# Performance work log

Hardware: AMD Instinct MI355X
Metric: run time of the kernel (lower is better)

The kernel has to match this reference:

```python
"""Hybrid parallel-head-group backbone (4 layers) for a diffusion / flow-matching generator over latent tokens.

Inputs:  x (BATCH, SEQ, D_MODEL) noisy latent tokens on a flattened grid of width GRID_W,
         c (BATCH, D_MODEL) per-sample conditioning vector, ctx (BATCH, CTX_LEN, D_MODEL) context tokens,
         c_ctx (D_MODEL,) learned modulation vector for context tokens, plus per-layer parameters (stacked on axis 0).
Output:  (BATCH, SEQ, D_MODEL) final-RMSNorm latent stream.
Each layer: adaLN-modulated RMSNorm -> one combined input projection whose columns are partitioned into four
head groups (bidirectional S5 SSM + GLU | bidirectional mLSTM | differential attention with 2-D axial rotary |
bidirectional GLA) -> concat -> one output projection -> gated residual; then adaLN RMSNorm -> squared-ReLU MLP ->
gated residual. Context tokens share all weights, are modulated by c_ctx and read only context; latent tokens read
context + latent (attention: one softmax over [context keys ; latent keys]; recurrences start from the final
context state of the same direction).
"""
import math
import numpy as np
import jax
import jax.numpy as jnp
from jax import lax

D_MODEL = 1024
BATCH = 2
SEQ = 16384
DEPTH = 4

CTX_LEN = 256
GRID_W = 64
N_MIXERS = 4
GROUP_W = D_MODEL // N_MIXERS
D_FF = 4 * D_MODEL
NORM_EPS = 1e-6

S5_CH = 16
S5_GROUPS = GROUP_W // S5_CH
S5_STATE = 64
S5_DT_MIN = 1e-3
S5_DT_MAX = 1e-1

ML_HEADS = 4
ML_DH = GROUP_W // ML_HEADS
ML_CHUNK = 128
ML_CONV = 3

DA_HEADS = 4
DA_DQK = GROUP_W // (2 * DA_HEADS)
DA_DV = 2 * DA_DQK
Q_BLOCK = 128
ROPE_BASE = 10000.0

GLA_HEADS = 4
GLA_DK = GROUP_W // (2 * GLA_HEADS)
GLA_DV = GROUP_W // GLA_HEADS
GLA_RANK = 16
GLA_TAU = 16.0
GLA_CHUNK = 16

IN_WIDTHS = (
    GROUP_W,
    GROUP_W, GROUP_W, GROUP_W, GROUP_W, 4 * ML_HEADS,
    GROUP_W, GROUP_W, GROUP_W,
    GLA_HEADS * GLA_DK, GLA_HEADS * GLA_DK, GROUP_W, GROUP_W, 2 * GLA_RANK,
)
IN_DIM = sum(IN_WIDTHS)


F32 = jnp.float32


def rms_norm(x, g):
    xf = x.astype(F32)
    y = xf * lax.rsqrt(jnp.mean(xf * xf, axis=-1, keepdims=True) + NORM_EPS)
    return y * g.astype(F32)


def split_cols(z):
    idx = np.cumsum(IN_WIDTHS)[:-1].tolist()
    return jnp.split(z, idx, axis=-1)


def to_heads(t, n_heads, dh):
    return t.astype(F32).reshape(t.shape[0], t.shape[1], n_heads, dh).transpose(0, 2, 1, 3)


def merge_heads(t):
    b, h, l, d = t.shape
    return t.transpose(0, 2, 1, 3).reshape(b, l, h * d)


def rev(t, d, axis):
    return jnp.flip(t, axis=axis) if d == 1 else t


def short_conv(x, w, b):
    pad = w.shape[0] // 2
    y = lax.conv_general_dilated(x, w[:, None, :].astype(x.dtype), window_strides=(1,), padding=[(pad, pad)],
                                 dimension_numbers=('NWC', 'WIO', 'NWC'), feature_group_count=x.shape[-1])
    return y + b


def axial_rope(n_tok, dim):
    rows = n_tok // GRID_W
    row = jnp.repeat(jnp.arange(rows, dtype=F32), GRID_W)
    col = jnp.tile(jnp.arange(GRID_W, dtype=F32), rows)
    n_freq = dim // 4
    inv = ROPE_BASE ** (-jnp.arange(n_freq, dtype=F32) / n_freq)
    ang = jnp.concatenate([row[:, None] * inv, col[:, None] * inv], axis=-1)
    return jnp.cos(ang), jnp.sin(ang)


def apply_rope(x, cos, sin):
    c = cos[None, :, None, None, :]
    s = sin[None, :, None, None, :]
    x1, x2 = x[..., 0::2], x[..., 1::2]
    return jnp.stack([x1 * c - x2 * s, x1 * s + x2 * c], axis=-1).reshape(x.shape)


def s5_discretize(lam_re, lam_im, log_step, b_re, b_im):
    lam_re, lam_im = lam_re.astype(F32), lam_im.astype(F32)
    b_re, b_im = b_re.astype(F32), b_im.astype(F32)
    dt = jnp.exp(log_step.astype(F32))[:, None]
    mag = jnp.exp(lam_re * dt)
    lb_re, lb_im = mag * jnp.cos(lam_im * dt), mag * jnp.sin(lam_im * dt)
    den = lam_re * lam_re + lam_im * lam_im
    fr = ((lb_re - 1.0) * lam_re + lb_im * lam_im) / den
    fi = (lb_im * lam_re - (lb_re - 1.0) * lam_im) / den
    bb_re = fr[..., None] * b_re - fi[..., None] * b_im
    bb_im = fr[..., None] * b_im + fi[..., None] * b_re
    return lb_re, lb_im, bb_re, bb_im


def complex_linear_combine(e1, e2):
    a1r, a1i, b1r, b1i = e1
    a2r, a2i, b2r, b2i = e2
    return (a2r * a1r - a2i * a1i, a2r * a1i + a2i * a1r,
            a2r * b1r - a2i * b1i + b2r, a2r * b1i + a2i * b1r + b2i)


def s5_scan(u, lb_re, lb_im, bb_re, bb_im, h0_re, h0_im):
    bu_re = jnp.einsum('blgh,gph->blgp', u, bb_re)
    bu_im = jnp.einsum('blgh,gph->blgp', u, bb_im)
    bu_re = bu_re.at[:, 0].add(lb_re * h0_re - lb_im * h0_im)
    bu_im = bu_im.at[:, 0].add(lb_re * h0_im + lb_im * h0_re)
    a_re = jnp.broadcast_to(lb_re, bu_re.shape)
    a_im = jnp.broadcast_to(lb_im, bu_im.shape)
    _, _, h_re, h_im = lax.associative_scan(complex_linear_combine, (a_re, a_im, bu_re, bu_im), axis=1)
    return h_re, h_im


def s5_readout(h_re, h_im, c_re, c_im):
    return (jnp.einsum('blgp,ghp->blgh', h_re, c_re.astype(F32))
            - jnp.einsum('blgp,ghp->blgh', h_im, c_im.astype(F32)))


def s5_direction(u_ctx, u_lat, lam_re, lam_im, log_step, b_re, b_im, c_re, c_im, d, need_ctx):
    lb_re, lb_im, bb_re, bb_im = s5_discretize(lam_re, lam_im, log_step, b_re, b_im)
    uc, ul = rev(u_ctx, d, 1), rev(u_lat, d, 1)
    zero = jnp.zeros((uc.shape[0], S5_GROUPS, S5_STATE), F32)
    hc_re, hc_im = s5_scan(uc, lb_re, lb_im, bb_re, bb_im, zero, zero)
    hl_re, hl_im = s5_scan(ul, lb_re, lb_im, bb_re, bb_im, hc_re[:, -1], hc_im[:, -1])
    y_lat = rev(s5_readout(hl_re, hl_im, c_re, c_im), d, 1)
    y_ctx = rev(s5_readout(hc_re, hc_im, c_re, c_im), d, 1) if need_ctx else None
    return y_ctx, y_lat


def s5_mixer(u_ctx, u_lat, p, need_ctx):
    def grouped(u):
        return u.astype(F32).reshape(u.shape[0], u.shape[1], S5_GROUPS, S5_CH)
    uc, ul = grouped(u_ctx), grouped(u_lat)
    outs = [s5_direction(uc, ul, p['s5_lam_re'][d], p['s5_lam_im'][d], p['s5_log_step'][d],
                         p['s5_b_re'][d], p['s5_b_im'][d], p['s5_c_re'][d], p['s5_c_im'][d], d, need_ctx)
            for d in range(2)]
    d_skip = p['s5_d'].reshape(S5_GROUPS, S5_CH)

    def glu(y, u):
        y = (y + d_skip * u).reshape(u.shape[0], u.shape[1], GROUP_W)
        g = jax.nn.gelu(y)
        return g * jax.nn.sigmoid(g @ p['s5_glu_w'] + p['s5_glu_b'])

    y_lat = glu(outs[0][1] + outs[1][1], ul)
    y_ctx = glu(outs[0][0] + outs[1][0], uc) if need_ctx else None
    return y_ctx, y_lat


def mlstm_chunked(q, k, v, ig, lf, state, chunk, need_out):
    '''q, k, v: (B, H, L, D); ig = log input gate, lf = log forget gate: (B, H, L).
    state = (C (B,H,D,D), n (B,H,D), m (B,H)) with true memory C * exp(m), n * exp(m).'''
    bsz, nh, n_tok, dh = q.shape
    nc = n_tok // chunk
    qc = q.reshape(bsz, nh, nc, chunk, dh)
    kc = k.reshape(bsz, nh, nc, chunk, dh)
    vc = v.reshape(bsz, nh, nc, chunk, dh)
    igc = ig.reshape(bsz, nh, nc, chunk)
    bcum = jnp.cumsum(lf.reshape(bsz, nh, nc, chunk), axis=-1)
    btot = bcum[..., -1]
    w = btot[..., None] - bcum + igc
    g = jnp.max(w, axis=-1)
    e = jnp.exp(w - g[..., None])
    c_chunk = jnp.einsum('bhcs,bhcsv,bhcsk->bhcvk', e, vc, kc)
    n_chunk = jnp.einsum('bhcs,bhcsk->bhck', e, kc)

    def step(carry, inp):
        c_st, n_st, m_st = carry
        bt, gt, ct, nt = inp
        m_new = jnp.maximum(bt + m_st, gt)
        a = jnp.exp(bt + m_st - m_new)
        s = jnp.exp(gt - m_new)
        c_new = a[..., None, None] * c_st + s[..., None, None] * ct
        n_new = a[..., None] * n_st + s[..., None] * nt
        return (c_new, n_new, m_new), (c_st, n_st, m_st)

    mv = lambda t: jnp.moveaxis(t, 2, 0)
    final, (c_prev, n_prev, m_prev) = lax.scan(step, state, (mv(btot), mv(g), mv(c_chunk), mv(n_chunk)))
    if not need_out:
        return None, final
    c_prev = jnp.moveaxis(c_prev, 0, 2)
    n_prev = jnp.moveaxis(n_prev, 0, 2)
    m_prev = jnp.moveaxis(m_prev, 0, 2)

    lower = jnp.tril(jnp.ones((chunk, chunk), bool))
    dmat = jnp.where(lower, bcum[..., :, None] - bcum[..., None, :] + igc[..., None, :], -jnp.inf)
    inter = bcum + m_prev[..., None]
    m_t = jnp.maximum(inter, jnp.max(dmat, axis=-1))
    sc = jnp.einsum('bhctd,bhcsd->bhcts', qc, kc) * jnp.exp(dmat - m_t[..., None])
    a_int = jnp.exp(inter - m_t)
    num = (jnp.einsum('bhcts,bhcsv->bhctv', sc, vc)
           + a_int[..., None] * jnp.einsum('bhcvk,bhctk->bhctv', c_prev, qc))
    den = jnp.sum(sc, axis=-1) + a_int * jnp.einsum('bhck,bhctk->bhct', n_prev, qc)
    h = num / jnp.maximum(jnp.abs(den), jnp.exp(-m_t))[..., None]
    return h.reshape(bsz, nh, n_tok, dh), final


def mlstm_prep(q_in, k_in, v, gates, p):
    bsz, n_tok = q_in.shape[:2]
    qk = jax.nn.silu(short_conv(jnp.concatenate([q_in, k_in], axis=-1).astype(F32), p['ml_conv_w'], p['ml_conv_b']))
    q, k = jnp.split(qk, 2, axis=-1)
    gt = (gates + p['ml_gate_b']).astype(F32).reshape(bsz, n_tok, 4, ML_HEADS).transpose(0, 2, 3, 1)
    ig = gt[:, 0::2]
    lf = jax.nn.log_sigmoid(gt[:, 1::2])
    return (to_heads(q, ML_HEADS, ML_DH), to_heads(k, ML_HEADS, ML_DH) * ML_DH ** -0.5,
            to_heads(v, ML_HEADS, ML_DH), ig, lf)


def mlstm_mixer(zc, zl, p, need_ctx):
    cq, ck, cv, cig, clf = mlstm_prep(zc[0], zc[1], zc[2], zc[4], p)
    lq, lk, lv, lig, llf = mlstm_prep(zl[0], zl[1], zl[2], zl[4], p)
    bsz = lq.shape[0]
    zero = (jnp.zeros((bsz, ML_HEADS, ML_DH, ML_DH), F32), jnp.zeros((bsz, ML_HEADS, ML_DH), F32),
            jnp.zeros((bsz, ML_HEADS), F32))
    h_lat, h_ctx = 0.0, 0.0
    for d in range(2):
        hc, st = mlstm_chunked(rev(cq, d, 2), rev(ck, d, 2), rev(cv, d, 2), rev(cig[:, d], d, 2),
                               rev(clf[:, d], d, 2), zero, ML_CHUNK, need_ctx)
        hl, _ = mlstm_chunked(rev(lq, d, 2), rev(lk, d, 2), rev(lv, d, 2), rev(lig[:, d], d, 2),
                              rev(llf[:, d], d, 2), st, ML_CHUNK, True)
        h_lat = h_lat + rev(hl, d, 2)
        if need_ctx:
            h_ctx = h_ctx + rev(hc, d, 2)
    gain = p['ml_norm_g'].reshape(ML_HEADS, 1, ML_DH)

    def finish(h, o):
        return jax.nn.sigmoid(o.astype(F32)) * merge_heads(rms_norm(h, gain))

    y_ctx = finish(h_ctx, zc[3]) if need_ctx else None
    return y_ctx, finish(h_lat, zl[3])


def diff_attention_mixer(zc, zl, p, layer_idx, need_ctx):
    def heads_qk(t):
        return t.astype(F32).reshape(t.shape[0], t.shape[1], DA_HEADS, 2, DA_DQK)

    def heads_v(t):
        return t.astype(F32).reshape(t.shape[0], t.shape[1], DA_HEADS, DA_DV)

    scale = DA_DQK ** -0.5
    bsz, n_tok = zl[0].shape[:2]
    cos, sin = axial_rope(n_tok, DA_DQK)
    ql = apply_rope(heads_qk(zl[0]), cos, sin) * scale
    kl = apply_rope(heads_qk(zl[1]), cos, sin)
    vl = heads_v(zl[2])
    qc, kc, vc = heads_qk(zc[0]) * scale, heads_qk(zc[1]), heads_v(zc[2])
    lam_init = 0.8 - 0.6 * math.exp(-0.3 * layer_idx)
    lp = p['da_lam'].astype(F32)
    lam = jnp.exp(jnp.sum(lp[0] * lp[1])) - jnp.exp(jnp.sum(lp[2] * lp[3])) + lam_init
    k_all = jnp.concatenate([kc, kl], axis=1)
    v_all = jnp.concatenate([vc, vl], axis=1)

    def attend(qb, keys, vals):
        s = jnp.einsum('bqhmd,bkhmd->bhmqk', qb, keys)
        pr = jax.nn.softmax(s, axis=-1)
        w = pr[:, :, 0] - lam * pr[:, :, 1]
        return jnp.einsum('bhqk,bkhv->bqhv', w, vals)

    nb = n_tok // Q_BLOCK
    qblocks = jnp.moveaxis(ql.reshape(bsz, nb, Q_BLOCK, DA_HEADS, 2, DA_DQK), 1, 0)
    o_l = lax.map(lambda qb: attend(qb, k_all, v_all), qblocks)
    o_l = jnp.moveaxis(o_l, 0, 1).reshape(bsz, n_tok, DA_HEADS, DA_DV)

    def finish(o):
        o = rms_norm(o, p['da_norm_g']) * (1.0 - lam_init)
        return o.reshape(o.shape[0], o.shape[1], GROUP_W)

    y_ctx = finish(attend(qc, kc, vc)) if need_ctx else None
    return y_ctx, finish(o_l)


def gla_chunked(q, k, v, la, s0, chunk, need_out):
    '''q, k, la (log alpha): (B, H, L, K); v: (B, H, L, V); s0: (B, H, K, V).
    S_t = diag(alpha_t) S_{t-1} + k_t^T v_t,  o_t = q_t S_t.'''
    bsz, nh, n_tok, dk = q.shape
    dv = v.shape[-1]
    nc = n_tok // chunk
    qc = q.reshape(bsz, nh, nc, chunk, dk)
    kc = k.reshape(bsz, nh, nc, chunk, dk)
    vc = v.reshape(bsz, nh, nc, chunk, dv)
    bcum = jnp.cumsum(la.reshape(bsz, nh, nc, chunk, dk), axis=3)
    btot = bcum[:, :, :, -1]
    s_chunk = jnp.einsum('bhctk,bhctv->bhckv', kc * jnp.exp(btot[:, :, :, None] - bcum), vc)

    def step(s, inp):
        dec, sc = inp
        return jnp.exp(dec)[..., None] * s + sc, s

    s_final, s_prev = lax.scan(step, s0, (jnp.moveaxis(btot, 2, 0), jnp.moveaxis(s_chunk, 2, 0)))
    if not need_out:
        return None, s_final
    s_prev = jnp.moveaxis(s_prev, 0, 2)
    o_inter = jnp.einsum('bhctk,bhckv->bhctv', qc * jnp.exp(bcum), s_prev)
    lower = jnp.tril(jnp.ones((chunk, chunk), bool))[:, :, None]
    decay = jnp.exp(jnp.where(lower, bcum[:, :, :, :, None, :] - bcum[:, :, :, None, :, :], -jnp.inf))
    att = jnp.einsum('bhctk,bhcsk,bhctsk->bhcts', qc, kc, decay)
    o = o_inter + jnp.einsum('bhcts,bhcsv->bhctv', att, vc)
    return o.reshape(bsz, nh, n_tok, dv), s_final


def gla_prep(q, k, v, a_lr, p):
    bsz, n_tok = q.shape[:2]
    a_lr = a_lr.astype(F32).reshape(bsz, n_tok, 2, GLA_RANK)
    la = jax.nn.log_sigmoid(jnp.einsum('bldr,drk->bldk', a_lr, p['gla_alpha_w']) + p['gla_alpha_b']) / GLA_TAU
    la = la.reshape(bsz, n_tok, 2, GLA_HEADS, GLA_DK).transpose(2, 0, 3, 1, 4)
    return (to_heads(q, GLA_HEADS, GLA_DK) * GLA_DK ** -0.5, to_heads(k, GLA_HEADS, GLA_DK),
            to_heads(v, GLA_HEADS, GLA_DV), la)


def gla_mixer(zc, zl, p, need_ctx):
    cq, ck, cv, cla = gla_prep(zc[0], zc[1], zc[2], zc[4], p)
    lq, lk, lv, lla = gla_prep(zl[0], zl[1], zl[2], zl[4], p)
    zero = jnp.zeros((lq.shape[0], GLA_HEADS, GLA_DK, GLA_DV), F32)
    o_lat, o_ctx = 0.0, 0.0
    for d in range(2):
        oc, st = gla_chunked(rev(cq, d, 2), rev(ck, d, 2), rev(cv, d, 2), rev(cla[d], d, 2), zero, GLA_CHUNK, need_ctx)
        ol, _ = gla_chunked(rev(lq, d, 2), rev(lk, d, 2), rev(lv, d, 2), rev(lla[d], d, 2), st, GLA_CHUNK, True)
        o_lat = o_lat + rev(ol, d, 2)
        if need_ctx:
            o_ctx = o_ctx + rev(oc, d, 2)

    def finish(o, r):
        return merge_heads(rms_norm(o, p['gla_norm_g'])) * jax.nn.silu(r.astype(F32))

    y_ctx = finish(o_ctx, zc[3]) if need_ctx else None
    return y_ctx, finish(o_lat, zl[3])


def sq_relu_mlp(h, w1, w2):
    return jnp.square(jax.nn.relu(h @ w1)) @ w2


def hybrid_layer(x_lat, x_ctx, mod_lat, mod_ctx, p, layer_idx, need_ctx):
    sh1, sc1, g1, sh2, sc2, g2 = jnp.split(mod_lat[:, None, :], 6, axis=-1)
    csh1, csc1, cg1, csh2, csc2, cg2 = jnp.split(mod_ctx, 6, axis=-1)
    hl = rms_norm(x_lat, p['norm1_g']) * (1.0 + sc1) + sh1
    hc = rms_norm(x_ctx, p['norm1_g']) * (1.0 + csc1) + csh1
    zl = split_cols(hl @ p['w_in'])
    zc = split_cols(hc @ p['w_in'])
    s5 = s5_mixer(zc[0], zl[0], p, need_ctx)
    ml = mlstm_mixer(zc[1:6], zl[1:6], p, need_ctx)
    da = diff_attention_mixer(zc[6:9], zl[6:9], p, layer_idx, need_ctx)
    gl = gla_mixer(zc[9:14], zl[9:14], p, need_ctx)
    mix_l = jnp.concatenate([s5[1], ml[1], da[1], gl[1]], axis=-1) @ p['w_out']
    x_lat = x_lat + g1 * mix_l
    hl2 = rms_norm(x_lat, p['norm2_g']) * (1.0 + sc2) + sh2
    x_lat = x_lat + g2 * sq_relu_mlp(hl2, p['mlp_w1'], p['mlp_w2'])
    if need_ctx:
        mix_c = jnp.concatenate([s5[0], ml[0], da[0], gl[0]], axis=-1) @ p['w_out']
        x_ctx = x_ctx + cg1 * mix_c
        hc2 = rms_norm(x_ctx, p['norm2_g']) * (1.0 + csc2) + csh2
        x_ctx = x_ctx + cg2 * sq_relu_mlp(hc2, p['mlp_w1'], p['mlp_w2'])
    return x_lat, x_ctx


def setup_inputs(seed: int = 0) -> dict:
    key = jax.random.key(seed)
    ks = list(jax.random.split(key, 40))
    cnt = [0]

    def nk():
        cnt[0] += 1
        return ks[cnt[0] - 1]

    def nrm(shape, scale):
        return jax.random.normal(nk(), shape, F32) * scale

    L = DEPTH
    G, P = S5_GROUPS, S5_STATE
    f_bias = jnp.linspace(3.0, 6.0, ML_HEADS, dtype=F32)
    log_dt = (jax.random.uniform(nk(), (L, 2, G), F32) * (math.log(S5_DT_MAX) - math.log(S5_DT_MIN))
              + math.log(S5_DT_MIN))
    return {
        'x': nrm((BATCH, SEQ, D_MODEL), 1.0),
        'c': nrm((BATCH, D_MODEL), 1.0),
        'ctx': nrm((BATCH, CTX_LEN, D_MODEL), 1.0),
        'c_ctx': nrm((D_MODEL,), 1.0),
        'ada_w': nrm((L, D_MODEL, 6 * D_MODEL), 0.5 * D_MODEL ** -0.5),
        'ada_b': nrm((L, 6 * D_MODEL), 0.02),
        'norm1_g': 1.0 + nrm((L, D_MODEL), 0.02),
        'norm2_g': 1.0 + nrm((L, D_MODEL), 0.02),
        'w_in': nrm((L, D_MODEL, IN_DIM), D_MODEL ** -0.5),
        's5_lam_re': -0.5 + nrm((L, 2, G, P), 0.01),
        's5_lam_im': math.pi * jnp.arange(P, dtype=F32) + nrm((L, 2, G, P), 0.01),
        's5_log_step': log_dt,
        's5_b_re': nrm((L, 2, G, P, S5_CH), (2 * S5_CH) ** -0.5),
        's5_b_im': nrm((L, 2, G, P, S5_CH), (2 * S5_CH) ** -0.5),
        's5_c_re': nrm((L, 2, G, S5_CH, P), P ** -0.5),
        's5_c_im': nrm((L, 2, G, S5_CH, P), P ** -0.5),
        's5_d': nrm((L, GROUP_W), 1.0),
        's5_glu_w': nrm((L, GROUP_W, GROUP_W), GROUP_W ** -0.5),
        's5_glu_b': nrm((L, GROUP_W), 0.02),
        'ml_conv_w': nrm((L, ML_CONV, 2 * GROUP_W), ML_CONV ** -0.5),
        'ml_conv_b': nrm((L, 2 * GROUP_W), 0.02),
        'ml_gate_b': jnp.concatenate([nrm((L, ML_HEADS), 0.1), f_bias + nrm((L, ML_HEADS), 0.1),
                                      nrm((L, ML_HEADS), 0.1), f_bias + nrm((L, ML_HEADS), 0.1)], axis=-1),
        'ml_norm_g': 1.0 + nrm((L, GROUP_W), 0.02),
        'da_lam': nrm((L, 4, DA_DQK), 0.1),
        'da_norm_g': 1.0 + nrm((L, DA_DV), 0.02),
        'gla_alpha_w': nrm((L, 2, GLA_RANK, GLA_HEADS * GLA_DK), GLA_RANK ** -0.5),
        'gla_alpha_b': nrm((L, 2, GLA_HEADS * GLA_DK), 0.1),
        'gla_norm_g': 1.0 + nrm((L, GLA_DV), 0.02),
        'w_out': nrm((L, D_MODEL, D_MODEL), D_MODEL ** -0.5),
        'mlp_w1': nrm((L, D_MODEL, D_FF), D_MODEL ** -0.5),
        'mlp_w2': nrm((L, D_FF, D_MODEL), D_FF ** -0.5),
        'final_norm_g': 1.0 + nrm((D_MODEL,), 0.02),
    }


def reference(x, c, ctx, c_ctx, ada_w, ada_b, norm1_g, norm2_g, w_in, s5_lam_re, s5_lam_im, s5_log_step,
              s5_b_re, s5_b_im, s5_c_re, s5_c_im, s5_d, s5_glu_w, s5_glu_b, ml_conv_w, ml_conv_b, ml_gate_b,
              ml_norm_g, da_lam, da_norm_g, gla_alpha_w, gla_alpha_b, gla_norm_g, w_out, mlp_w1, mlp_w2,
              final_norm_g):
    x_lat, x_ctx = x, ctx
    for l in range(DEPTH):
        p = dict(norm1_g=norm1_g[l], norm2_g=norm2_g[l], w_in=w_in[l],
                 s5_lam_re=s5_lam_re[l], s5_lam_im=s5_lam_im[l], s5_log_step=s5_log_step[l],
                 s5_b_re=s5_b_re[l], s5_b_im=s5_b_im[l], s5_c_re=s5_c_re[l], s5_c_im=s5_c_im[l],
                 s5_d=s5_d[l], s5_glu_w=s5_glu_w[l], s5_glu_b=s5_glu_b[l],
                 ml_conv_w=ml_conv_w[l], ml_conv_b=ml_conv_b[l], ml_gate_b=ml_gate_b[l], ml_norm_g=ml_norm_g[l],
                 da_lam=da_lam[l], da_norm_g=da_norm_g[l],
                 gla_alpha_w=gla_alpha_w[l], gla_alpha_b=gla_alpha_b[l], gla_norm_g=gla_norm_g[l],
                 w_out=w_out[l], mlp_w1=mlp_w1[l], mlp_w2=mlp_w2[l])
        mod_lat = jax.nn.silu(c) @ ada_w[l] + ada_b[l]
        mod_ctx = jax.nn.silu(c_ctx) @ ada_w[l] + ada_b[l]
        x_lat, x_ctx = hybrid_layer(x_lat, x_ctx, mod_lat, mod_ctx, p, l, l < DEPTH - 1)
    return rms_norm(x_lat, final_norm_g)
```

## Files before the change

### kernel.hip

```cpp
#include <hip/hip_runtime.h>
#include <hip/hip_cooperative_groups.h>
#include <stdint.h>
#include <stdio.h>
namespace cg = cooperative_groups;

#ifndef MEGA
#define MEGA 1
#endif

#define NT 256
typedef unsigned short ushort_t;
using bf16x8 = __attribute__((ext_vector_type(8))) short;
using f32x4 = __attribute__((ext_vector_type(4))) float;
using f32x16 = __attribute__((ext_vector_type(16))) float;

constexpr int B_ = 2, SEQ = 16384, CTX = 256, TOK = SEQ + CTX, NTOK = B_ * TOK, DM = 1024, DEPTH = 4;
constexpr int IND = 2864, INDP = 2944, DFF = 4096, NCH = 130;
constexpr int MLST_SZ = 4224;
constexpr int GLST_SZ = 2112;
constexpr int SMEM_BYTES = 66 * 1024;

constexpr int ZC_S5U = 0, ZC_MLQ = 256, ZC_MLK = 512, ZC_MLV = 768, ZC_MLO = 1024, ZC_MLG = 1280;
constexpr int ZC_DAQ = 1296, ZC_DAK = 1552, ZC_DAV = 1808;
constexpr int ZC_GLQ = 2064, ZC_GLK = 2192, ZC_GLV = 2320, ZC_GLR = 2576, ZC_GLA = 2832;

struct Params {
  const float *x, *c, *ctx, *c_ctx, *ada_w, *ada_b, *norm1_g, *norm2_g, *w_in, *s5_lam_re, *s5_lam_im, *s5_log_step,
      *s5_b_re, *s5_b_im, *s5_c_re, *s5_c_im, *s5_d, *s5_glu_w, *s5_glu_b, *ml_conv_w, *ml_conv_b, *ml_gate_b,
      *ml_norm_g, *da_lam, *da_norm_g, *gla_alpha_w, *gla_alpha_b, *gla_norm_g, *w_out, *mlp_w1, *mlp_w2, *final_norm_g;
  float* out;
  float* xres;
  ushort_t* z;
  ushort_t* mix;
  ushort_t* hidden;
  ushort_t *wt_in, *wt_out, *w1t, *w2t, *glut;
  ushort_t* mlqk;
  ushort_t* s5g;
  float* mlst;
  float* mod;
  ushort_t* h;
  float* alpha;
  float* gates;
  float* s5st;
  float* glast;
  ushort_t* vt;
};

__device__ __forceinline__ int ltid() { int t = threadIdx.x; asm volatile("" : "+v"(t)); return t; }
__device__ __forceinline__ int launder_s(int x) { asm volatile("" : "+s"(x)); return x; }
__device__ __forceinline__ float bf2f(ushort_t u) { return __uint_as_float(((unsigned)u) << 16); }
__device__ __forceinline__ ushort_t f2bf(float f) {
  unsigned u = __float_as_uint(f);
  u += 0x7fffu + ((u >> 16) & 1u);
  return (ushort_t)(u >> 16);
}
__device__ __forceinline__ unsigned pack2(float a, float b) {
  typedef __bf16 bf2_t __attribute__((ext_vector_type(2)));
  typedef float f2_t __attribute__((ext_vector_type(2)));
  f2_t v = {a, b};
  return __builtin_bit_cast(unsigned, __builtin_convertvector(v, bf2_t));
}
__device__ __forceinline__ float wave_sum(float v) {
#pragma unroll
  for (int o = 32; o; o >>= 1) v += __shfl_xor(v, o);
  return v;
}
__device__ __forceinline__ float sigmoidf_(float x) { return 1.f / (1.f + __expf(-x)); }
__device__ __forceinline__ float logsigmoidf_(float x) { return fminf(x, 0.f) - log1pf(__expf(-fabsf(x))); }
__device__ __forceinline__ void unpack8(uint4 v, float* f) {
  f[0] = __uint_as_float(v.x << 16); f[1] = __uint_as_float(v.x & 0xffff0000u);
  f[2] = __uint_as_float(v.y << 16); f[3] = __uint_as_float(v.y & 0xffff0000u);
  f[4] = __uint_as_float(v.z << 16); f[5] = __uint_as_float(v.z & 0xffff0000u);
  f[6] = __uint_as_float(v.w << 16); f[7] = __uint_as_float(v.w & 0xffff0000u);
}
__device__ __forceinline__ int dir_chunk(int d, int c) { return d == 0 ? c : (c < 2 ? 1 - c : 131 - c); }

__device__ void phase_init(const Params& P, int bid, int nblk, char* smem) {
  const int tid = ltid();
  size_t total4 = (size_t)NTOK * 256;
  for (size_t i = (size_t)bid * NT + tid; i < total4; i += (size_t)nblk * NT) {
    int r = (int)(i >> 8), c4 = (int)(i & 255);
    int b = r / TOK, t = r % TOK;
    const float4* src = (t < CTX) ? (const float4*)(P.ctx + ((size_t)(b * CTX + t)) * DM)
                                  : (const float4*)(P.x + ((size_t)(b * SEQ + t - CTX)) * DM);
    ((float4*)P.xres)[i] = src[c4];
  }
  float* sv = (float*)smem;
  float* red = sv + 3072;
  for (int i = tid; i < 3072; i += NT) {
    int row = i >> 10, k = i & 1023;
    float v = (row < 2) ? P.c[row * DM + k] : P.c_ctx[k];
    sv[i] = v / (1.f + expf(-v));
  }
  __syncthreads();
  for (int item = bid; item < 4 * 96; item += nblk) {
    int l = item / 96, cgp = item % 96;
    int jj = tid & 63, kq = tid >> 6;
    int col = cgp * 64 + jj;
    const float* w = P.ada_w + (size_t)l * DM * 6144 + col;
    float a0 = 0, a1 = 0, a2 = 0;
    for (int k = kq * 256; k < kq * 256 + 256; ++k) {
      float wv = w[(size_t)k * 6144];
      a0 += sv[k] * wv; a1 += sv[1024 + k] * wv; a2 += sv[2048 + k] * wv;
    }
    red[(kq * 3 + 0) * 64 + jj] = a0; red[(kq * 3 + 1) * 64 + jj] = a1; red[(kq * 3 + 2) * 64 + jj] = a2;
    __syncthreads();
    if (tid < 192) {
      int row = tid >> 6;
      float s = red[(0 * 3 + row) * 64 + jj] + red[(1 * 3 + row) * 64 + jj] + red[(2 * 3 + row) * 64 + jj] +
                red[(3 * 3 + row) * 64 + jj] + P.ada_b[l * 6144 + col];
      P.mod[(l * 3 + row) * 6144 + col] = s;
    }
    __syncthreads();
  }
}

__device__ void conv_tile(const float* __restrict__ W, int Nsrc, int K, ushort_t* Wt, int kt, int nt, int Nvalid, float* tile) {
  const int tid = ltid();
#pragma unroll
  for (int p = 0; p < 4; ++p) {
    int kk = p * 16 + (tid >> 4), nn = (tid & 15) * 4;
    int n = nt * 64 + nn;
    float4 v = make_float4(0, 0, 0, 0);
    if (n < Nvalid) v = *(const float4*)(W + (size_t)(kt * 64 + kk) * Nsrc + n);
    tile[kk * 65 + nn + 0] = v.x; tile[kk * 65 + nn + 1] = v.y; tile[kk * 65 + nn + 2] = v.z; tile[kk * 65 + nn + 3] = v.w;
  }
  __syncthreads();
#pragma unroll
  for (int p = 0; p < 4; ++p) {
    int nn = p * 16 + (tid >> 4), kk = (tid & 15) * 4;
    uint2 o;
    o.x = pack2(tile[(kk + 0) * 65 + nn], tile[(kk + 1) * 65 + nn]);
    o.y = pack2(tile[(kk + 2) * 65 + nn], tile[(kk + 3) * 65 + nn]);
    *(uint2*)(Wt + (size_t)(nt * 64 + nn) * K + kt * 64 + kk) = o;
  }
  __syncthreads();
}
__device__ void phase_convw(const Params& P, int l, int bid, int nblk, char* smem) {
  float* tile = (float*)smem;
  const int n0 = 16 * 46, n1 = n0 + 256, n2 = n1 + 1024, n3 = n2 + 1024, n4 = n3 + 16;
  for (int it = bid; it < n4; it += nblk) {
    if (it < n0) conv_tile(P.w_in + (size_t)l * DM * IND, IND, DM, P.wt_in, it / 46, it % 46, IND, tile);
    else if (it < n1) { int i = it - n0; conv_tile(P.w_out + (size_t)l * DM * DM, DM, DM, P.wt_out, i / 16, i % 16, DM, tile); }
    else if (it < n2) { int i = it - n1; conv_tile(P.mlp_w1 + (size_t)l * DM * DFF, DFF, DM, P.w1t, i / 64, i % 64, DFF, tile); }
    else if (it < n3) { int i = it - n2; conv_tile(P.mlp_w2 + (size_t)l * DFF * DM, DM, DFF, P.w2t, i / 16, i % 16, DM, tile); }
    else { int i = it - n3; conv_tile(P.s5_glu_w + (size_t)l * 256 * 256, 256, 256, P.glut, i / 4, i % 4, 256, tile); }
  }
}

__device__ void phase_norm(const Params& P, int l, int which, int bid, int nblk) {
  const int wid = ltid() >> 6, lane = ltid() & 63;
  const float* g = (which == 0 ? P.norm1_g : P.norm2_g) + l * DM;
  const int shoff = which == 0 ? 0 : 3072, scoff = shoff + 1024;
  for (int r = bid * 4 + wid; r < NTOK; r += nblk * 4) {
    int b = r / TOK, t = r % TOK;
    int mrow = (t < CTX) ? 2 : b;
    const float* md = P.mod + (l * 3 + mrow) * 6144;
    const float4* xr = (const float4*)(P.xres + (size_t)r * DM);
    float4 v[4];
    float ss = 0;
#pragma unroll
    for (int i = 0; i < 4; ++i) {
      v[i] = xr[lane + 64 * i];
      ss += v[i].x * v[i].x + v[i].y * v[i].y + v[i].z * v[i].z + v[i].w * v[i].w;
    }
    ss = wave_sum(ss);
    float rstd = rsqrtf(ss * (1.f / DM) + 1e-6f);
#pragma unroll
    for (int i = 0; i < 4; ++i) {
      int col = (lane + 64 * i) * 4;
      float4 gg = *(const float4*)(g + col);
      float4 sc = *(const float4*)(md + scoff + col);
      float4 sh = *(const float4*)(md + shoff + col);
      float y0 = v[i].x * rstd * gg.x * (1.f + sc.x) + sh.x;
      float y1 = v[i].y * rstd * gg.y * (1.f + sc.y) + sh.y;
      float y2 = v[i].z * rstd * gg.z * (1.f + sc.z) + sh.z;
      float y3 = v[i].w * rstd * gg.w * (1.f + sc.w) + sh.w;
      uint2 o; o.x = pack2(y0, y1); o.y = pack2(y2, y3);
      *(uint2*)(P.h + (size_t)r * DM + col) = o;
    }
  }
}

enum { G_ZIN = 0, G_GLU = 1, G_WOUT = 2, G_W1 = 3, G_W2 = 4 };
template <int MODE>
__device__ void gemm_phase(const Params& P, int l, const ushort_t* A, const ushort_t* Bt, int K, int ntn, int bid, int nblk, char* smem) {
  ushort_t* As = (ushort_t*)smem;
  ushort_t* Bs = As + 128 * 72;
  const int tid = ltid(), wid = tid >> 6, lane = tid & 63, fr = lane & 15, fq = lane >> 4, wr = wid >> 1, wc = wid & 1;
  const int ntiles = (NTOK / 128) * ntn;
  const int nk = K / 64;
  for (int tile = bid; tile < ntiles; tile += nblk) {
    const int mt = tile / ntn, nt = tile % ntn;
    const int row0 = mt * 128, col0 = nt * 128;
    f32x4 acc[4][4];
#pragma unroll
    for (int m = 0; m < 4; ++m)
#pragma unroll
      for (int n = 0; n < 4; ++n) acc[m][n] = f32x4{0.f, 0.f, 0.f, 0.f};
    const ushort_t* Ag = A + (size_t)row0 * K;
    const ushort_t* Bg = Bt + (size_t)col0 * K;
    const int lrr = tid >> 3, lck = tid & 7;
    const ushort_t* Ap = Ag + (size_t)lrr * K + lck * 8;
    const ushort_t* Bp = Bg + (size_t)lrr * K + lck * 8;
    const size_t rs32 = (size_t)32 * K;
    uint4 ra0 = *(const uint4*)(Ap), ra1 = *(const uint4*)(Ap + rs32), ra2 = *(const uint4*)(Ap + 2 * rs32), ra3 = *(const uint4*)(Ap + 3 * rs32);
    uint4 rb0 = *(const uint4*)(Bp), rb1 = *(const uint4*)(Bp + rs32), rb2 = *(const uint4*)(Bp + 2 * rs32), rb3 = *(const uint4*)(Bp + 3 * rs32);
    ushort_t* Asw = As + lrr * 72 + lck * 8;
    ushort_t* Bsw = Bs + lrr * 72 + lck * 8;
    for (int kt = 0; kt < nk; ++kt) {
      *(uint4*)(Asw) = ra0; *(uint4*)(Asw + 32 * 72) = ra1; *(uint4*)(Asw + 64 * 72) = ra2; *(uint4*)(Asw + 96 * 72) = ra3;
      *(uint4*)(Bsw) = rb0; *(uint4*)(Bsw + 32 * 72) = rb1; *(uint4*)(Bsw + 64 * 72) = rb2; *(uint4*)(Bsw + 96 * 72) = rb3;
      __syncthreads();
      if (kt + 1 < nk) {
        const int ko = (kt + 1) * 64;
        ra0 = *(const uint4*)(Ap + ko); ra1 = *(const uint4*)(Ap + rs32 + ko); ra2 = *(const uint4*)(Ap + 2 * rs32 + ko); ra3 = *(const uint4*)(Ap + 3 * rs32 + ko);
        rb0 = *(const uint4*)(Bp + ko); rb1 = *(const uint4*)(Bp + rs32 + ko); rb2 = *(const uint4*)(Bp + 2 * rs32 + ko); rb3 = *(const uint4*)(Bp + 3 * rs32 + ko);
      }
#pragma unroll
      for (int ks = 0; ks < 2; ++ks) {
        bf16x8 a[4], b[4];
#pragma unroll
        for (int m = 0; m < 4; ++m) a[m] = *(const bf16x8*)(As + (wr * 64 + m * 16 + fr) * 72 + ks * 32 + fq * 8);
#pragma unroll
        for (int n = 0; n < 4; ++n) b[n] = *(const bf16x8*)(Bs + (wc * 64 + n * 16 + fr) * 72 + ks * 32 + fq * 8);
#pragma unroll
        for (int m = 0; m < 4; ++m)
#pragma unroll
          for (int n = 0; n < 4; ++n) acc[m][n] = __builtin_amdgcn_mfma_f32_16x16x32_bf16(a[m], b[n], acc[m][n], 0, 0, 0);
      }
      __syncthreads();
    }
#pragma unroll
    for (int m = 0; m < 4; ++m) {
#pragma unroll
      for (int j = 0; j < 4; ++j) {
        const int row = row0 + wr * 64 + m * 16 + fq * 4 + j;
        int mrow = 0;
        if (MODE == G_WOUT || MODE == G_W2) { int b = row / TOK, t = row % TOK; mrow = (t < CTX) ? 2 : b; }
#pragma unroll
        for (int n = 0; n < 4; ++n) {
          const int col = col0 + wc * 64 + n * 16 + fr;
          const float v = acc[m][n][j];
          if (MODE == G_ZIN) {
            if (col < IND) {
              P.z[(size_t)row * IND + col] = f2bf(v);
              if (col >= ZC_MLG && col < ZC_MLG + 16) P.gates[(size_t)row * 48 + col - ZC_MLG] = v;
              else if (col >= ZC_GLA) P.gates[(size_t)row * 48 + 16 + col - ZC_GLA] = v;
            }
          } else if (MODE == G_GLU) {
            float g = bf2f(P.s5g[(size_t)row * 256 + col]);
            float val = v + P.s5_glu_b[l * 256 + col];
            P.mix[(size_t)row * DM + col] = f2bf(g * sigmoidf_(val));
          } else if (MODE == G_WOUT) {
            float gate = P.mod[(l * 3 + mrow) * 6144 + 2048 + col];
            P.xres[(size_t)row * DM + col] += gate * v;
          } else if (MODE == G_W1) {
            float rl = fmaxf(v, 0.f);
            P.hidden[(size_t)row * DFF + col] = f2bf(rl * rl);
          } else {
            float gate = P.mod[(l * 3 + mrow) * 6144 + 5120 + col];
            P.xres[(size_t)row * DM + col] += gate * v;
          }
        }
      }
    }
  }
}

__device__ void phase_prep(const Params& P, int l, int bid, int nblk) {
  const size_t gtid = (size_t)bid * NT + ltid(), gstride = (size_t)nblk * NT;
  for (size_t idx = gtid; idx < (size_t)NTOK * 512; idx += gstride) {
    int r = (int)(idx >> 9), c = (int)(idx & 511);
    int t = r % TOK;
    const float* cw = P.ml_conv_w + (size_t)l * 3 * 512;
    float x0 = bf2f(P.z[(size_t)r * IND + ZC_MLQ + c]);
    float y = cw[512 + c] * x0 + P.ml_conv_b[l * 512 + c];
    if (t != 0 && t != CTX) y += cw[c] * bf2f(P.z[(size_t)(r - 1) * IND + ZC_MLQ + c]);
    if (t != CTX - 1 && t != TOK - 1) y += cw[1024 + c] * bf2f(P.z[(size_t)(r + 1) * IND + ZC_MLQ + c]);
    float s = y * sigmoidf_(y);
    if (c >= 256) s *= 0.125f;
    P.mlqk[(size_t)r * 512 + c] = f2bf(s);
  }
  for (size_t idx = gtid; idx < (size_t)NTOK * 256; idx += gstride) {
    int r = (int)(idx >> 8), dk = (int)(idx & 255);
    int d = dk >> 7, kk = dk & 127;
    const float* W = P.gla_alpha_w + ((size_t)(l * 2 + d) * 16) * 128 + kk;
    const float* a = P.gates + (size_t)r * 48 + 16 + d * 16;
    float v = P.gla_alpha_b[(l * 2 + d) * 128 + kk];
#pragma unroll
    for (int rr = 0; rr < 16; ++rr) v += a[rr] * W[rr * 128];
    float la = logsigmoidf_(v) * (1.f / 16.f);
    P.alpha[(size_t)r * 256 + dk] = __expf(la);
  }
  const float qscale = 0.17677669529663687f;
  for (size_t idx = gtid; idx < (size_t)NTOK * 256; idx += gstride) {
    int r = (int)(idx >> 8), rem = (int)(idx & 255);
    int which = rem >> 7, hm = (rem >> 4) & 7, i = rem & 15;
    int t = r % TOK;
    unsigned* p = (unsigned*)(P.z + (size_t)r * IND + (which ? ZC_DAK : ZC_DAQ) + hm * 32 + 2 * i);
    unsigned u = *p;
    float x1 = __uint_as_float(u << 16), x2 = __uint_as_float(u & 0xffff0000u);
    float o1 = x1, o2 = x2;
    if (t >= CTX) {
      int tl = t - CTX;
      float posv = (i < 8) ? (float)(tl >> 6) : (float)(tl & 63);
      float inv = powf(10000.f, -(float)(i & 7) * 0.125f);
      float ang = posv * inv;
      float cs = cosf(ang), sn = sinf(ang);
      o1 = x1 * cs - x2 * sn;
      o2 = x1 * sn + x2 * cs;
    }
    if (!which) { o1 *= qscale; o2 *= qscale; }
    *p = pack2(o1, o2);
  }
}

struct S5Par { float lbr, lbi; float bbr[16], bbi[16]; };
__device__ __forceinline__ void s5_params(const Params& P, int l, int d, int g, int p, S5Par& q) {
  int gi = (l * 2 + d) * 16 + g, idx = gi * 64 + p;
  float lre = P.s5_lam_re[idx], lim = P.s5_lam_im[idx];
  float dt = expf(P.s5_log_step[gi]);
  float mag = expf(lre * dt);
  q.lbr = mag * cosf(lim * dt); q.lbi = mag * sinf(lim * dt);
  float den = lre * lre + lim * lim;
  float fr_ = ((q.lbr - 1.f) * lre + q.lbi * lim) / den;
  float fi_ = (q.lbi * lre - (q.lbr - 1.f) * lim) / den;
#pragma unroll
  for (int h = 0; h < 16; ++h) {
    float br = P.s5_b_re[(size_t)idx * 16 + h], bi = P.s5_b_im[(size_t)idx * 16 + h];
    q.bbr[h] = fr_ * br - fi_ * bi;
    q.bbi[h] = fr_ * bi + fi_ * br;
  }
}
__device__ __forceinline__ void s5_stage_u(const Params& P, int b, int g, int j, int d, int lane, ushort_t* us) {
#pragma unroll
  for (int q = 0; q < 2; ++q) {
    int s = lane * 2 + q;
    int nl = d == 0 ? s : 127 - s;
    const uint4* src = (const uint4*)(P.z + (size_t)(b * TOK + j * 128 + nl) * IND + ZC_S5U + g * 16);
    uint4 v0 = src[0], v1 = src[1];
    *(uint4*)(us + s * 16) = v0;
    *(uint4*)(us + s * 16 + 8) = v1;
  }
}
__device__ void phase_s5_p1(const Params& P, int l, int bid, int nblk, char* smem) {
  const int wid = ltid() >> 6, lane = ltid() & 63;
  ushort_t* us = (ushort_t*)smem + wid * 2048;
  const int nitems = B_ * 2 * 16 * NCH;
  for (int base = bid * 4; base < nitems; base += nblk * 4) {
    int item = base + wid;
    int c = item % NCH, g = (item / NCH) % 16, d = (item / (NCH * 16)) % 2, b = item / (NCH * 32);
    int j = dir_chunk(d, c);
    S5Par q;
    s5_params(P, l, d, g, lane, q);
    __syncthreads();
    s5_stage_u(P, b, g, j, d, lane, us);
    __syncthreads();
    float hr = 0.f, hi = 0.f;
    for (int s = 0; s < 128; ++s) {
      float u[16];
      unpack8(*(const uint4*)(us + s * 16), u);
      unpack8(*(const uint4*)(us + s * 16 + 8), u + 8);
      float bur = 0.f, bui = 0.f;
#pragma unroll
      for (int h = 0; h < 16; ++h) { bur += q.bbr[h] * u[h]; bui += q.bbi[h] * u[h]; }
      float nr = q.lbr * hr - q.lbi * hi + bur;
      float ni = q.lbr * hi + q.lbi * hr + bui;
      hr = nr; hi = ni;
    }
    float2* st = (float2*)(P.s5st + (size_t)item * 128);
    st[lane] = make_float2(hr, hi);
  }
}
__device__ void phase_s5_p2(const Params& P, int l, int bid, int nblk) {
  const int wid = ltid() >> 6, lane = ltid() & 63;
  for (int it = bid * 4 + wid; it < B_ * 2 * 16; it += nblk * 4) {
    int g = it % 16, d = (it / 16) % 2;
    int gi = (l * 2 + d) * 16 + g, idx = gi * 64 + lane;
    float lre = P.s5_lam_re[idx], lim = P.s5_lam_im[idx];
    float dt = expf(P.s5_log_step[gi]);
    float mag = expf(lre * dt);
    float ar = mag * cosf(lim * dt), ai = mag * sinf(lim * dt);
#pragma unroll
    for (int i = 0; i < 7; ++i) { float nr = ar * ar - ai * ai, ni = 2.f * ar * ai; ar = nr; ai = ni; }
    float cr = 0.f, ci = 0.f;
    float2* st = (float2*)(P.s5st + (size_t)it * NCH * 128);
    for (int c0 = 0; c0 < NCH; c0 += 10) {
      float2 x[10];
#pragma unroll
      for (int i = 0; i < 10; ++i) x[i] = st[(c0 + i) * 64 + lane];
#pragma unroll
      for (int i = 0; i < 10; ++i) {
        st[(c0 + i) * 64 + lane] = make_float2(cr, ci);
        float nr = ar * cr - ai * ci + x[i].x;
        float ni = ar * ci + ai * cr + x[i].y;
        cr = nr; ci = ni;
      }
    }
  }
}
template <int DIR>
__device__ __forceinline__ void s5_p3_dir(const Params& P, int l, int b, int g, int j, int lane, ushort_t* us, ushort_t* hs, float* ys) {
  const int fr = lane & 15, fq = lane >> 4;
  const int c = dir_chunk(DIR, j);
  S5Par q;
  s5_params(P, l, DIR, g, lane, q);
  bf16x8 cb[4];
  {
    const float* cre = P.s5_c_re + ((size_t)((l * 2 + DIR) * 16 + g) * 16 + fr) * 64;
    const float* cim = P.s5_c_im + ((size_t)((l * 2 + DIR) * 16 + g) * 16 + fr) * 64;
#pragma unroll
    for (int ks = 0; ks < 4; ++ks) {
#pragma unroll
      for (int e = 0; e < 8; ++e) {
        int k = ks * 32 + fq * 8 + e, p = k >> 1;
        float v = (e & 1) ? -cim[p] : cre[p];
        cb[ks][e] = (short)f2bf(v);
      }
    }
  }
  float2 st = ((const float2*)(P.s5st + (size_t)(((b * 2 + DIR) * 16 + g) * NCH + c) * 128))[lane];
  float hr = st.x, hi = st.y;
  __syncthreads();
  s5_stage_u(P, b, g, j, DIR, lane, us);
  __syncthreads();
  const int col = g * 16 + fr;
  const float dsk = P.s5_d[l * 256 + col];
#pragma unroll 1
  for (int sbi = 0; sbi < 8; ++sbi) {
    const int nsb = DIR == 0 ? sbi : 7 - sbi;
    for (int tii = 0; tii < 16; ++tii) {
      const int s = sbi * 16 + tii;
      const int tin = DIR == 0 ? tii : 15 - tii;
      float u[16];
      unpack8(*(const uint4*)(us + s * 16), u);
      unpack8(*(const uint4*)(us + s * 16 + 8), u + 8);
      float bur = 0.f, bui = 0.f;
#pragma unroll
      for (int h = 0; h < 16; ++h) { bur += q.bbr[h] * u[h]; bui += q.bbi[h] * u[h]; }
      float nr = q.lbr * hr - q.lbi * hi + bur;
      float ni = q.lbr * hi + q.lbi * hr + bui;
      hr = nr; hi = ni;
      *(unsigned*)(hs + tin * 136 + 2 * lane) = pack2(hr, hi);
    }
    __syncthreads();
    f32x4 acc = f32x4{0.f, 0.f, 0.f, 0.f};
#pragma unroll
    for (int ks = 0; ks < 4; ++ks) {
      bf16x8 a = *(const bf16x8*)(hs + fr * 136 + ks * 32 + fq * 8);
      acc = __builtin_amdgcn_mfma_f32_16x16x32_bf16(a, cb[ks], acc, 0, 0, 0);
    }
    if (DIR == 0) {
#pragma unroll
      for (int jx = 0; jx < 4; ++jx) ys[(nsb * 16 + fq * 4 + jx) * 16 + fr] = acc[jx];
    } else {
#pragma unroll
      for (int jx = 0; jx < 4; ++jx) {
        const int tl = nsb * 16 + fq * 4 + jx;
        const size_t r = (size_t)(b * TOK + j * 128 + tl);
        float uval = bf2f(P.z[r * IND + ZC_S5U + col]);
        float y = acc[jx] + ys[tl * 16 + fr] + dsk * uval;
        float t3 = 0.7978845608028654f * (y + 0.044715f * y * y * y);
        float gl = 0.5f * y * (1.f + tanhf(t3));
        P.s5g[r * 256 + col] = f2bf(gl);
      }
    }
    __syncthreads();
  }
}
__device__ void phase_s5_p3(const Params& P, int l, int bid, int nblk, char* smem) {
  const int wid = ltid() >> 6, lane = ltid() & 63;
  ushort_t* us = (ushort_t*)smem + wid * 2048;
  ushort_t* hs = (ushort_t*)smem + 4 * 2048 + wid * (16 * 136);
  float* ys = (float*)(smem + 16384 + 17408) + wid * 2048;
  const int nitems = B_ * 16 * NCH;
  for (int base = bid * 4; base < nitems; base += nblk * 4) {
    int item = base + wid;
    int j = item % NCH, g = (item / NCH) % 16, b = item / (NCH * 16);
    s5_p3_dir<0>(P, l, b, g, j, lane, us, hs, ys);
    s5_p3_dir<1>(P, l, b, g, j, lane, us, hs, ys);
  }
}

__device__ __forceinline__ void ml_stage(const Params& P, int l, int b, int h, int d, int j, int sb, int lane, float* ks, float* qs,
                                         float* vs, float* gs, bool need_q) {
  const int ti = lane >> 2, part = lane & 3;
  const int sl = sb * 16 + ti;
  const int nl = d == 0 ? sl : 127 - sl;
  const size_t r = (size_t)(b * TOK + j * 128 + nl);
  float f[16];
  {
    const uint4* src = (const uint4*)(P.mlqk + r * 512 + 256 + h * 64 + part * 16);
    unpack8(src[0], f); unpack8(src[1], f + 8);
    float4* dst = (float4*)(ks + ti * 64 + part * 16);
    dst[0] = make_float4(f[0], f[1], f[2], f[3]); dst[1] = make_float4(f[4], f[5], f[6], f[7]);
    dst[2] = make_float4(f[8], f[9], f[10], f[11]); dst[3] = make_float4(f[12], f[13], f[14], f[15]);
  }
  if (need_q) {
    const uint4* src = (const uint4*)(P.mlqk + r * 512 + h * 64 + part * 16);
    unpack8(src[0], f); unpack8(src[1], f + 8);
    float4* dst = (float4*)(qs + ti * 64 + part * 16);
    dst[0] = make_float4(f[0], f[1], f[2], f[3]); dst[1] = make_float4(f[4], f[5], f[6], f[7]);
    dst[2] = make_float4(f[8], f[9], f[10], f[11]); dst[3] = make_float4(f[12], f[13], f[14], f[15]);
  }
  {
    const uint4* src = (const uint4*)(P.z + r * IND + ZC_MLV + h * 64 + part * 16);
    unpack8(src[0], f); unpack8(src[1], f + 8);
    float4* dst = (float4*)(vs + ti * 64 + part * 16);
    dst[0] = make_float4(f[0], f[1], f[2], f[3]); dst[1] = make_float4(f[4], f[5], f[6], f[7]);
    dst[2] = make_float4(f[8], f[9], f[10], f[11]); dst[3] = make_float4(f[12], f[13], f[14], f[15]);
  }
  if (part == 0) {
    float ig = P.gates[r * 48 + (2 * d) * 4 + h] + P.ml_gate_b[l * 16 + (2 * d) * 4 + h];
    float fp = P.gates[r * 48 + (2 * d + 1) * 4 + h] + P.ml_gate_b[l * 16 + (2 * d + 1) * 4 + h];
    gs[ti * 2] = ig;
    gs[ti * 2 + 1] = logsigmoidf_(fp);
  }
}
#define ML_WAVE_LDS (3 * 1024 + 32)
__device__ void phase_ml_p1(const Params& P, int l, int bid, int nblk, char* smem) {
  const int wid = ltid() >> 6, lane = ltid() & 63;
  float* ks = (float*)smem + wid * ML_WAVE_LDS;
  float* qs = ks + 1024; float* vs = qs + 1024; float* gs = vs + 1024;
  const int nitems = B_ * 4 * 2 * NCH;
  for (int base = bid * 4; base < nitems; base += nblk * 4) {
    int item = base + wid;
    int c = item % NCH, d = (item / NCH) % 2, h = (item / (NCH * 2)) % 4, b = item / (NCH * 8);
    int j = dir_chunk(d, c);
    float C[64];
#pragma unroll
    for (int k = 0; k < 64; ++k) C[k] = 0.f;
    float n = 0.f, m = -INFINITY, bsum = 0.f;
    for (int sb = 0; sb < 8; ++sb) {
      __syncthreads();
      ml_stage(P, l, b, h, d, j, sb, lane, ks, qs, vs, gs, false);
      __syncthreads();
      for (int ti = 0; ti < 16; ++ti) {
        float ig = gs[ti * 2], lf = gs[ti * 2 + 1];
        float vv = vs[ti * 64 + lane];
        float mn = fmaxf(lf + m, ig);
        float a = __expf(lf + m - mn), sc = __expf(ig - mn);
        m = mn; bsum += lf;
        float sv = sc * vv;
        const float4* k4 = (const float4*)(ks + ti * 64);
#pragma unroll
        for (int k = 0; k < 16; ++k) {
          float4 kv = k4[k];
          C[4 * k + 0] = a * C[4 * k + 0] + sv * kv.x; C[4 * k + 1] = a * C[4 * k + 1] + sv * kv.y;
          C[4 * k + 2] = a * C[4 * k + 2] + sv * kv.z; C[4 * k + 3] = a * C[4 * k + 3] + sv * kv.w;
        }
        n = a * n + sc * ks[ti * 64 + lane];
      }
    }
    float* st = P.mlst + (size_t)item * MLST_SZ;
#pragma unroll
    for (int k = 0; k < 64; ++k) st[k * 64 + lane] = C[k];
    st[4096 + lane] = n;
    if (lane == 0) { st[4160] = m; st[4161] = bsum; }
  }
}
__device__ void phase_ml_p2(const Params& P, int bid, int nblk) {
  const int wid = ltid() >> 6, lane = ltid() & 63;
  for (int it = bid * 4 + wid; it < 16 * 65; it += nblk * 4) {
    int bhd = it / 65, slab = it % 65;
    int e = slab * 64 + lane;
    float st = 0.f, m = 0.f;
    float* base = P.mlst + (size_t)bhd * NCH * MLST_SZ;
    for (int c0 = 0; c0 < NCH; c0 += 10) {
      float x[10], gt[10], bt[10];
#pragma unroll
      for (int i = 0; i < 10; ++i) {
        const float* pc = base + (size_t)(c0 + i) * MLST_SZ;
        x[i] = pc[e]; gt[i] = pc[4160]; bt[i] = pc[4161];
      }
#pragma unroll
      for (int i = 0; i < 10; ++i) {
        float* pc = base + (size_t)(c0 + i) * MLST_SZ;
        float mn = fmaxf(bt[i] + m, gt[i]);
        float a = __expf(bt[i] + m - mn), s = __expf(gt[i] - mn);
        pc[e] = st;
        st = a * st + s * x[i];
        if (slab == 0 && lane == 0) pc[4162] = m;
        m = mn;
      }
    }
  }
}
__device__ void phase_ml_p3(const Params& P, int l, int bid, int nblk, char* smem) {
  const int wid = ltid() >> 6, lane = ltid() & 63;
  float* ks = (float*)smem + wid * ML_WAVE_LDS;
  float* qs = ks + 1024; float* vs = qs + 1024; float* gs = vs + 1024;
  const int nitems = B_ * 4 * 2 * NCH;
  for (int base = bid * 4; base < nitems; base += nblk * 4) {
    int item = base + wid;
    int c = item % NCH, d = (item / NCH) % 2, h = (item / (NCH * 2)) % 4, b = item / (NCH * 8);
    int j = dir_chunk(d, c);
    const float* st = P.mlst + (size_t)item * MLST_SZ;
    float C[64];
#pragma unroll
    for (int k = 0; k < 64; ++k) C[k] = st[k * 64 + lane];
    float n = st[4096 + lane], m = st[4162];
    ushort_t* outp = d == 0 ? (P.mix + 256 + h * 64 + lane) : (P.z + ZC_MLQ + h * 64 + lane);
    const size_t ostride = d == 0 ? DM : IND;
    for (int sb = 0; sb < 8; ++sb) {
      __syncthreads();
      ml_stage(P, l, b, h, d, j, sb, lane, ks, qs, vs, gs, true);
      __syncthreads();
      for (int ti = 0; ti < 16; ++ti) {
        float ig = gs[ti * 2], lf = gs[ti * 2 + 1];
        float vv = vs[ti * 64 + lane];
        float mn = fmaxf(lf + m, ig);
        float a = __expf(lf + m - mn), sc = __expf(ig - mn);
        m = mn;
        float sv = sc * vv;
        const float4* k4 = (const float4*)(ks + ti * 64);
        const float4* q4 = (const float4*)(qs + ti * 64);
        float num0 = 0.f, num1 = 0.f, num2 = 0.f, num3 = 0.f;
#pragma unroll
        for (int k = 0; k < 16; ++k) {
          float4 kv = k4[k], qv = q4[k];
          C[4 * k + 0] = a * C[4 * k + 0] + sv * kv.x; C[4 * k + 1] = a * C[4 * k + 1] + sv * kv.y;
          C[4 * k + 2] = a * C[4 * k + 2] + sv * kv.z; C[4 * k + 3] = a * C[4 * k + 3] + sv * kv.w;
          num0 += C[4 * k + 0] * qv.x; num1 += C[4 * k + 1] * qv.y; num2 += C[4 * k + 2] * qv.z; num3 += C[4 * k + 3] * qv.w;
        }
        n = a * n + sc * ks[ti * 64 + lane];
        float den = wave_sum(n * qs[ti * 64 + lane]);
        float hv = ((num0 + num1) + (num2 + num3)) / fmaxf(fabsf(den), __expf(-m));
        int sl = sb * 16 + ti;
        int nl = d == 0 ? sl : 127 - sl;
        size_t r = (size_t)(b * TOK + j * 128 + nl);
        outp[r * ostride] = f2bf(hv);
      }
    }
  }
}

#define GL_WAVE_LDS (512 * 3 + 1024)
__device__ __forceinline__ void gl_stage(const Params& P, int b, int h, int d, int j, int sb, int lane, float* ks, float* qs,
                                         float* as, float* vs, bool need_q) {
  const int ti = lane >> 2, part = lane & 3;
  const int sl = sb * 16 + ti;
  const int nl = d == 0 ? sl : 127 - sl;
  const size_t r = (size_t)(b * TOK + j * 128 + nl);
  float f[16];
  {
    unpack8(*(const uint4*)(P.z + r * IND + ZC_GLK + h * 32 + part * 8), f);
    float4* dst = (float4*)(ks + ti * 32 + part * 8);
    dst[0] = make_float4(f[0], f[1], f[2], f[3]); dst[1] = make_float4(f[4], f[5], f[6], f[7]);
  }
  if (need_q) {
    const float qs_ = 0.17677669529663687f;
    unpack8(*(const uint4*)(P.z + r * IND + ZC_GLQ + h * 32 + part * 8), f);
    float4* dst = (float4*)(qs + ti * 32 + part * 8);
    dst[0] = make_float4(f[0] * qs_, f[1] * qs_, f[2] * qs_, f[3] * qs_);
    dst[1] = make_float4(f[4] * qs_, f[5] * qs_, f[6] * qs_, f[7] * qs_);
  }
  {
    const float4* src = (const float4*)(P.alpha + r * 256 + d * 128 + h * 32 + part * 8);
    float4* dst = (float4*)(as + ti * 32 + part * 8);
    dst[0] = src[0]; dst[1] = src[1];
  }
  {
    const uint4* src = (const uint4*)(P.z + r * IND + ZC_GLV + h * 64 + part * 16);
    unpack8(src[0], f); unpack8(src[1], f + 8);
    float4* dst = (float4*)(vs + ti * 64 + part * 16);
    dst[0] = make_float4(f[0], f[1], f[2], f[3]); dst[1] = make_float4(f[4], f[5], f[6], f[7]);
    dst[2] = make_float4(f[8], f[9], f[10], f[11]); dst[3] = make_float4(f[12], f[13], f[14], f[15]);
  }
}
__device__ void phase_gl_p1(const Params& P, int bid, int nblk, char* smem) {
  const int wid = ltid() >> 6, lane = ltid() & 63;
  float* ks = (float*)smem + wid * GL_WAVE_LDS;
  float* qs = ks + 512; float* as = qs + 512; float* vs = as + 512;
  const int nitems = B_ * 4 * 2 * NCH;
  for (int base = bid * 4; base < nitems; base += nblk * 4) {
    int item = base + wid;
    int c = item % NCH, d = (item / NCH) % 2, h = (item / (NCH * 2)) % 4, b = item / (NCH * 8);
    int j = dir_chunk(d, c);
    float S[32];
#pragma unroll
    for (int k = 0; k < 32; ++k) S[k] = 0.f;
    float ap = 1.f;
    for (int sb = 0; sb < 8; ++sb) {
      __syncthreads();
      gl_stage(P, b, h, d, j, sb, lane, ks, qs, as, vs, false);
      __syncthreads();
      for (int ti = 0; ti < 16; ++ti) {
        float vv = vs[ti * 64 + lane];
        const float4* k4 = (const float4*)(ks + ti * 32);
        const float4* a4 = (const float4*)(as + ti * 32);
#pragma unroll
        for (int k = 0; k < 8; ++k) {
          float4 kv = k4[k], av = a4[k];
          S[4 * k + 0] = av.x * S[4 * k + 0] + kv.x * vv; S[4 * k + 1] = av.y * S[4 * k + 1] + kv.y * vv;
          S[4 * k + 2] = av.z * S[4 * k + 2] + kv.z * vv; S[4 * k + 3] = av.w * S[4 * k + 3] + kv.w * vv;
        }
        ap *= as[ti * 32 + (lane & 31)];
      }
    }
    float* st = P.glast + (size_t)item * GLST_SZ;
#pragma unroll
    for (int k = 0; k < 32; ++k) st[k * 64 + lane] = S[k];
    if (lane < 32) st[2048 + lane] = ap;
  }
}
__device__ void phase_gl_p2(const Params& P, int bid, int nblk) {
  const int wid = ltid() >> 6, lane = ltid() & 63;
  for (int it = bid * 4 + wid; it < 16 * 32; it += nblk * 4) {
    int bhd = it / 32, slab = it % 32;
    int e = slab * 64 + lane;
    float st = 0.f;
    float* base = P.glast + (size_t)bhd * NCH * GLST_SZ;
    for (int c0 = 0; c0 < NCH; c0 += 10) {
      float x[10], A[10];
#pragma unroll
      for (int i = 0; i < 10; ++i) {
        const float* pc = base + (size_t)(c0 + i) * GLST_SZ;
        x[i] = pc[e]; A[i] = pc[2048 + slab];
      }
#pragma unroll
      for (int i = 0; i < 10; ++i) {
        float* pc = base + (size_t)(c0 + i) * GLST_SZ;
        pc[e] = st;
        st = A[i] * st + x[i];
      }
    }
  }
}
__device__ void phase_gl_p3(const Params& P, int bid, int nblk, char* smem) {
  const int wid = ltid() >> 6, lane = ltid() & 63;
  float* ks = (float*)smem + wid * GL_WAVE_LDS;
  float* qs = ks + 512; float* as = qs + 512; float* vs = as + 512;
  const int nitems = B_ * 4 * 2 * NCH;
  for (int base = bid * 4; base < nitems; base += nblk * 4) {
    int item = base + wid;
    int c = item % NCH, d = (item / NCH) % 2, h = (item / (NCH * 2)) % 4, b = item / (NCH * 8);
    int j = dir_chunk(d, c);
    const float* st = P.glast + (size_t)item * GLST_SZ;
    float S[32];
#pragma unroll
    for (int k = 0; k < 32; ++k) S[k] = st[k * 64 + lane];
    ushort_t* outp = d == 0 ? (P.mix + 768 + h * 64 + lane) : (P.z + ZC_MLK + h * 64 + lane);
    const size_t ostride = d == 0 ? DM : IND;
    for (int sb = 0; sb < 8; ++sb) {
      __syncthreads();
      gl_stage(P, b, h, d, j, sb, lane, ks, qs, as, vs, true);
      __syncthreads();
      for (int ti = 0; ti < 16; ++ti) {
        float vv = vs[ti * 64 + lane];
        const float4* k4 = (const float4*)(ks + ti * 32);
        const float4* a4 = (const float4*)(as + ti * 32);
        const float4* q4 = (const float4*)(qs + ti * 32);
        float o0 = 0.f, o1 = 0.f, o2 = 0.f, o3 = 0.f;
#pragma unroll
        for (int k = 0; k < 8; ++k) {
          float4 kv = k4[k], av = a4[k], qv = q4[k];
          S[4 * k + 0] = av.x * S[4 * k + 0] + kv.x * vv; S[4 * k + 1] = av.y * S[4 * k + 1] + kv.y * vv;
          S[4 * k + 2] = av.z * S[4 * k + 2] + kv.z * vv; S[4 * k + 3] = av.w * S[4 * k + 3] + kv.w * vv;
          o0 += qv.x * S[4 * k + 0]; o1 += qv.y * S[4 * k + 1]; o2 += qv.z * S[4 * k + 2]; o3 += qv.w * S[4 * k + 3];
        }
        int sl = sb * 16 + ti;
        int nl = d == 0 ? sl : 127 - sl;
        size_t r = (size_t)(b * TOK + j * 128 + nl);
        outp[r * ostride] = f2bf((o0 + o1) + (o2 + o3));
      }
    }
  }
}
__device__ void phase_finish(const Params& P, int l, int bid, int nblk) {
  const int wid = ltid() >> 6, lane = ltid() & 63;
  for (int it = bid * 4 + wid; it < NTOK * 2; it += nblk * 4) {
    const int r = it >> 1, which = it & 1;
    const int ch = lane * 4;
    ushort_t* mp = P.mix + (size_t)r * DM + (which ? 768 : 256) + ch;
    const ushort_t* zp = P.z + (size_t)r * IND + (which ? ZC_MLK : ZC_MLQ) + ch;
    uint2 a = *(const uint2*)mp, bb = *(const uint2*)zp;
    float v[4];
    v[0] = __uint_as_float(a.x << 16) + __uint_as_float(bb.x << 16);
    v[1] = __uint_as_float(a.x & 0xffff0000u) + __uint_as_float(bb.x & 0xffff0000u);
    v[2] = __uint_as_float(a.y << 16) + __uint_as_float(bb.y << 16);
    v[3] = __uint_as_float(a.y & 0xffff0000u) + __uint_as_float(bb.y & 0xffff0000u);
    float ss = v[0] * v[0] + v[1] * v[1] + v[2] * v[2] + v[3] * v[3];
    ss += __shfl_xor(ss, 1); ss += __shfl_xor(ss, 2); ss += __shfl_xor(ss, 4); ss += __shfl_xor(ss, 8);
    float rstd = rsqrtf(ss * (1.f / 64.f) + 1e-6f);
    uint2 gz = *(const uint2*)(P.z + (size_t)r * IND + (which ? ZC_GLR : ZC_MLO) + ch);
    float gt[4] = {__uint_as_float(gz.x << 16), __uint_as_float(gz.x & 0xffff0000u), __uint_as_float(gz.y << 16),
                   __uint_as_float(gz.y & 0xffff0000u)};
    float o[4];
#pragma unroll
    for (int i = 0; i < 4; ++i) {
      if (which == 0) {
        float gain = P.ml_norm_g[l * 256 + ch + i];
        o[i] = sigmoidf_(gt[i]) * (v[i] * rstd * gain);
      } else {
        float gain = P.gla_norm_g[l * 64 + ((ch + i) & 63)];
        o[i] = (v[i] * rstd * gain) * (gt[i] * sigmoidf_(gt[i]));
      }
    }
    uint2 ov; ov.x = pack2(o[0], o[1]); ov.y = pack2(o[2], o[3]);
    *(uint2*)mp = ov;
  }
}

__device__ void phase_vt(const Params& P, int bid, int nblk, char* smem) {
  ushort_t* tile = (ushort_t*)smem;
  const int tid = ltid();
  const int nitems = B_ * 4 * (TOK / 64);
  for (int it = bid; it < nitems; it += nblk) {
    const int tb = it % 260, head = (it / 260) % 4, b = it / 1040;
    __syncthreads();
#pragma unroll
    for (int i = 0; i < 2; ++i) {
      int id = tid + 256 * i, tok = id >> 3, vc = id & 7;
      uint4 v = *(const uint4*)(P.z + (size_t)(b * TOK + tb * 64 + tok) * IND + ZC_DAV + head * 64 + vc * 8);
      unsigned* d = (unsigned*)(tile + tok * 66 + vc * 8);
      d[0] = v.x; d[1] = v.y; d[2] = v.z; d[3] = v.w;
    }
    __syncthreads();
#pragma unroll
    for (int i = 0; i < 2; ++i) {
      int id = tid + 256 * i, v = id >> 3, tc = id & 7;
      unsigned w[4];
#pragma unroll
      for (int e = 0; e < 4; ++e)
        w[e] = (unsigned)tile[(tc * 8 + 2 * e) * 66 + v] | ((unsigned)tile[(tc * 8 + 2 * e + 1) * 66 + v] << 16);
      *(uint4*)(P.vt + (size_t)((b * 4 + head) * 64 + v) * TOK + tb * 64 + tc * 8) = make_uint4(w[0], w[1], w[2], w[3]);
    }
  }
}

__device__ void phase_attn(const Params& P, int l, int bid, int nblk, char* smem) {
  ushort_t* Ks = (ushort_t*)smem;
  ushort_t* Vt = Ks + 64 * 72;
  const int tid = ltid(), wid = tid >> 6, lane = tid & 63, r = lane & 31, h = lane >> 5;
  const float lam_init = 0.8f - 0.6f * expf(-0.3f * (float)l);
  float lam;
  {
    const float* lp = P.da_lam + l * 128;
    float s01 = 0.f, s23 = 0.f;
    for (int i = 0; i < 32; ++i) { s01 += lp[i] * lp[32 + i]; s23 += lp[64 + i] * lp[96 + i]; }
    lam = expf(s01) - expf(s23) + lam_init;
  }
  const float LOG2E = 1.4426950408889634f;
  const int nitems = 1024 + 16;
  const int srow = tid >> 3, sck = tid & 7;
  for (int item = bid; item < nitems; item += nblk) {
    int b, head, q0, nkeys;
    if (item < 1024) { int qb = item % 128; head = (item / 128) % 4; b = item / 512; q0 = CTX + qb * 128; nkeys = TOK; }
    else { int i2 = item - 1024; int qb = i2 % 2; head = (i2 / 2) % 4; b = i2 / 8; q0 = qb * 128; nkeys = CTX; }
    const size_t qrow = (size_t)(b * TOK + q0 + wid * 32 + r);
    bf16x8 Qf[2][2];
#pragma unroll
    for (int mp = 0; mp < 2; ++mp)
#pragma unroll
      for (int s = 0; s < 2; ++s) Qf[mp][s] = *(const bf16x8*)(P.z + qrow * IND + ZC_DAQ + head * 64 + mp * 32 + 16 * s + 8 * h);
    f32x16 O[2][2];
#pragma unroll
    for (int mp = 0; mp < 2; ++mp)
#pragma unroll
      for (int mt = 0; mt < 2; ++mt)
#pragma unroll
        for (int i = 0; i < 16; ++i) O[mp][mt][i] = 0.f;
    float m[2] = {-INFINITY, -INFINITY}, lsum[2] = {0.f, 0.f};
    const ushort_t* kbase = P.z + (size_t)(b * TOK) * IND + ZC_DAK + head * 64 + (size_t)srow * IND + sck * 8;
    const ushort_t* vbase = P.vt + (size_t)((b * 4 + head) * 64 + srow) * TOK + sck * 8;
    uint4 rk0 = *(const uint4*)(kbase), rk1 = *(const uint4*)(kbase + (size_t)32 * IND);
    uint4 rv0 = *(const uint4*)(vbase), rv1 = *(const uint4*)(vbase + (size_t)32 * TOK);
    const int ntile = nkeys / 64;
    for (int kt = 0; kt < ntile; ++kt) {
      __syncthreads();
      *(uint4*)(Ks + srow * 72 + sck * 8) = rk0; *(uint4*)(Ks + (srow + 32) * 72 + sck * 8) = rk1;
      *(uint4*)(Vt + srow * 72 + sck * 8) = rv0; *(uint4*)(Vt + (srow + 32) * 72 + sck * 8) = rv1;
      __syncthreads();
      if (kt + 1 < ntile) {
        const ushort_t* kp = kbase + (size_t)((kt + 1) * 64) * IND;
        const ushort_t* vp = vbase + (kt + 1) * 64;
        rk0 = *(const uint4*)(kp); rk1 = *(const uint4*)(kp + (size_t)32 * IND);
        rv0 = *(const uint4*)(vp); rv1 = *(const uint4*)(vp + (size_t)32 * TOK);
      }
#pragma unroll
      for (int kb = 0; kb < 2; ++kb) {
        bf16x8 Pf[2][2];
#pragma unroll
        for (int mp = 0; mp < 2; ++mp) {
          f32x16 S;
#pragma unroll
          for (int i = 0; i < 16; ++i) S[i] = 0.f;
#pragma unroll
          for (int s = 0; s < 2; ++s) {
            bf16x8 a = *(const bf16x8*)(Ks + (kb * 32 + r) * 72 + mp * 32 + 16 * s + 8 * h);
            S = __builtin_amdgcn_mfma_f32_32x32x16_bf16(a, Qf[mp][s], S, 0, 0, 0);
          }
          float mx = S[0];
#pragma unroll
          for (int i = 1; i < 16; ++i) mx = fmaxf(mx, S[i]);
          mx = fmaxf(mx, __shfl_xor(mx, 32)) * LOG2E;
          if (__any(mx > m[mp])) {
            float mn = fmaxf(m[mp], mx);
            float al = __builtin_amdgcn_exp2f(m[mp] - mn);
            m[mp] = mn;
            lsum[mp] *= al;
#pragma unroll
            for (int i = 0; i < 16; ++i) { O[mp][0][i] *= al; O[mp][1][i] *= al; }
          }
          float p[16];
          float ps = 0.f;
#pragma unroll
          for (int i = 0; i < 16; ++i) { p[i] = __builtin_amdgcn_exp2f(fmaf(S[i], LOG2E, -m[mp])); ps += p[i]; }
          lsum[mp] += ps;
#pragma unroll
          for (int s = 0; s < 2; ++s) {
            uint4 w;
            w.x = pack2(p[8 * s + 0], p[8 * s + 1]); w.y = pack2(p[8 * s + 2], p[8 * s + 3]);
            w.z = pack2(p[8 * s + 4], p[8 * s + 5]); w.w = pack2(p[8 * s + 6], p[8 * s + 7]);
            Pf[mp][s] = __builtin_bit_cast(bf16x8, w);
          }
        }
#pragma unroll
        for (int mt = 0; mt < 2; ++mt) {
#pragma unroll
          for (int s = 0; s < 2; ++s) {
            const ushort_t* vp = Vt + (mt * 32 + r) * 72 + kb * 32 + 16 * s + 4 * h;
            uint2 lo = *(const uint2*)(vp), hi = *(const uint2*)(vp + 8);
            bf16x8 a = __builtin_bit_cast(bf16x8, make_uint4(lo.x, lo.y, hi.x, hi.y));
            O[0][mt] = __builtin_amdgcn_mfma_f32_32x32x16_bf16(a, Pf[0][s], O[0][mt], 0, 0, 0);
            O[1][mt] = __builtin_amdgcn_mfma_f32_32x32x16_bf16(a, Pf[1][s], O[1][mt], 0, 0, 0);
          }
        }
      }
    }
    const float l0 = lsum[0] + __shfl_xor(lsum[0], 32), l1 = lsum[1] + __shfl_xor(lsum[1], 32);
    const float i0 = 1.f / l0, i1 = lam / l1;
    float ss = 0.f;
#pragma unroll
    for (int mt = 0; mt < 2; ++mt)
#pragma unroll
      for (int i = 0; i < 16; ++i) {
        float v = O[0][mt][i] * i0 - O[1][mt][i] * i1;
        O[0][mt][i] = v;
        ss += v * v;
      }
    ss += __shfl_xor(ss, 32);
    const float rstd = rsqrtf(ss * (1.f / 64.f) + 1e-6f) * (1.f - lam_init);
    ushort_t* op = P.mix + qrow * DM + 512 + head * 64;
#pragma unroll
    for (int mt = 0; mt < 2; ++mt)
#pragma unroll
      for (int g = 0; g < 4; ++g) {
        const int v0 = mt * 32 + 8 * g + 4 * h;
        const float4 gn = *(const float4*)(P.da_norm_g + l * 64 + v0);
        uint2 o;
        o.x = pack2(O[0][mt][4 * g + 0] * rstd * gn.x, O[0][mt][4 * g + 1] * rstd * gn.y);
        o.y = pack2(O[0][mt][4 * g + 2] * rstd * gn.z, O[0][mt][4 * g + 3] * rstd * gn.w);
        *(uint2*)(op + v0) = o;
      }
  }
}

__device__ void phase_final(const Params& P, int bid, int nblk) {
  const int wid = ltid() >> 6, lane = ltid() & 63;
  for (int q = bid * 4 + wid; q < B_ * SEQ; q += nblk * 4) {
    int b = q / SEQ, tl = q % SEQ;
    const float4* xr = (const float4*)(P.xres + (size_t)(b * TOK + CTX + tl) * DM);
    float4 v[4];
    float ss = 0;
#pragma unroll
    for (int i = 0; i < 4; ++i) {
      v[i] = xr[lane + 64 * i];
      ss += v[i].x * v[i].x + v[i].y * v[i].y + v[i].z * v[i].z + v[i].w * v[i].w;
    }
    ss = wave_sum(ss);
    float rstd = rsqrtf(ss * (1.f / DM) + 1e-6f);
    float4* o = (float4*)(P.out + (size_t)q * DM);
#pragma unroll
    for (int i = 0; i < 4; ++i) {
      float4 gg = ((const float4*)P.final_norm_g)[lane + 64 * i];
      o[lane + 64 * i] = make_float4(v[i].x * rstd * gg.x, v[i].y * rstd * gg.y, v[i].z * rstd * gg.z, v[i].w * rstd * gg.w);
    }
  }
}

constexpr int NPH = 11;
__device__ __forceinline__ void run_phase(const Params& P, int l, int ph, int bid, int nblk, char* smem) {
  bid = launder_s(bid); nblk = launder_s(nblk); l = launder_s(l);
  switch (ph) {
    case 0: phase_convw(P, l, bid, nblk, smem); phase_norm(P, l, 0, bid, nblk); break;
    case 1: gemm_phase<G_ZIN>(P, l, P.h, P.wt_in, DM, INDP / 128, bid, nblk, smem); break;
    case 2: phase_vt(P, bid, nblk, smem); phase_prep(P, l, bid, nblk); break;
    case 3: phase_s5_p1(P, l, bid, nblk, smem); __syncthreads(); phase_ml_p1(P, l, bid, nblk, smem); __syncthreads();
            phase_gl_p1(P, bid, nblk, smem); break;
    case 4: phase_s5_p2(P, l, bid, nblk); phase_ml_p2(P, bid, nblk); phase_gl_p2(P, bid, nblk); __syncthreads();
            phase_attn(P, l, bid, nblk, smem); break;
    case 5: phase_s5_p3(P, l, bid, nblk, smem); __syncthreads(); phase_ml_p3(P, l, bid, nblk, smem); __syncthreads();
            phase_gl_p3(P, bid, nblk, smem); break;
    case 6: phase_finish(P, l, bid, nblk); __syncthreads(); gemm_phase<G_GLU>(P, l, P.s5g, P.glut, 256, 2, bid, nblk, smem); break;
    case 7: gemm_phase<G_WOUT>(P, l, P.mix, P.wt_out, DM, 8, bid, nblk, smem); break;
    case 8: phase_norm(P, l, 1, bid, nblk); break;
    case 9: gemm_phase<G_W1>(P, l, P.h, P.w1t, DM, 32, bid, nblk, smem); break;
    case 10: gemm_phase<G_W2>(P, l, P.hidden, P.w2t, DFF, 8, bid, nblk, smem); break;
  }
}

#if MEGA
__global__ void __launch_bounds__(NT, 2) k_mega(Params P) {
  __shared__ __attribute__((aligned(16))) char smem[SMEM_BYTES];
  cg::grid_group grid = cg::this_grid();
  const int bid = blockIdx.x, nblk = gridDim.x;
  phase_init(P, bid, nblk, smem);
  grid.sync();
  for (int l = 0; l < DEPTH; ++l) {
    for (int ph = 0; ph < NPH; ++ph) {
      run_phase(P, l, ph, bid, nblk, smem);
      grid.sync();
    }
  }
  phase_final(P, bid, nblk);
}
#else
__global__ void __launch_bounds__(NT, 2) k_init(Params P) {
  __shared__ __attribute__((aligned(16))) char smem[SMEM_BYTES];
  phase_init(P, blockIdx.x, gridDim.x, smem);
}
template <int PH>
__global__ void __launch_bounds__(NT, 2) k_phase(Params P, int l) {
  __shared__ __attribute__((aligned(16))) char smem[SMEM_BYTES];
  run_phase(P, l, PH, blockIdx.x, gridDim.x, smem);
}
__global__ void __launch_bounds__(NT, 2) k_final(Params P) { phase_final(P, blockIdx.x, gridDim.x); }
#endif

extern "C" void kernel_launch(void* const* d_in, const int* in_sizes, int n_in, void* d_out, int out_size, void* d_ws,
                              size_t ws_size, hipStream_t stream) {
  Params P{};
  const float** pp = (const float**)&P;
  for (int i = 0; i < 32; ++i) pp[i] = (const float*)d_in[i];
  P.out = (float*)d_out;
  char* w = (char*)d_ws;
  size_t off = 0;
  auto take = [&](size_t bytes) { char* p = w + off; off += (bytes + 255) & ~(size_t)255; return p; };
  P.xres = (float*)take((size_t)NTOK * DM * 4);
  char* R = take((size_t)NTOK * DFF * 2);
  P.z = (ushort_t*)R;
  P.mix = (ushort_t*)(R + (size_t)NTOK * IND * 2);
  P.hidden = (ushort_t*)R;
  P.wt_in = (ushort_t*)take((size_t)INDP * DM * 2);
  P.wt_out = (ushort_t*)take((size_t)DM * DM * 2);
  P.w1t = (ushort_t*)take((size_t)DFF * DM * 2);
  P.w2t = (ushort_t*)take((size_t)DM * DFF * 2);
  P.glut = (ushort_t*)take((size_t)256 * 256 * 2);
  P.mlqk = (ushort_t*)take((size_t)NTOK * 512 * 2);
  P.s5g = (ushort_t*)take((size_t)NTOK * 256 * 2);
  P.mlst = (float*)take((size_t)B_ * 4 * 2 * NCH * MLST_SZ * 4);
  P.mod = (float*)take((size_t)DEPTH * 3 * 6144 * 4);
  if (off > ws_size) { fprintf(stderr, "ws too small: need %zu have %zu\n", off, ws_size); return; }
  char* o = (char*)d_out;
  size_t ooff = 0;
  auto otake = [&](size_t bytes) { char* p = o + ooff; ooff += (bytes + 255) & ~(size_t)255; return p; };
  P.h = (ushort_t*)otake((size_t)NTOK * DM * 2);
  {
    char* hb = (char*)P.h;
    size_t ho = 0;
    auto htake = [&](size_t bytes) { char* p = hb + ho; ho += (bytes + 255) & ~(size_t)255; return p; };
    P.alpha = (float*)htake((size_t)NTOK * 256 * 4);
    P.s5st = (float*)htake((size_t)B_ * 2 * 16 * NCH * 128 * 4);
    P.glast = (float*)htake((size_t)B_ * 4 * 2 * NCH * GLST_SZ * 4);
    if (ho > (size_t)NTOK * DM * 2) { fprintf(stderr, "alias overflow\n"); return; }
  }
  P.gates = (float*)otake((size_t)NTOK * 48 * 4);
  P.vt = (ushort_t*)otake((size_t)B_ * 4 * 64 * TOK * 2);
  if (ooff > (size_t)out_size * 4) { fprintf(stderr, "out scratch too small\n"); return; }

#if MEGA
  static int grid_blocks = 0;
  if (!grid_blocks) {
    int dev = 0, cus = 0, per_cu = 0;
    hipGetDevice(&dev);
    hipDeviceGetAttribute(&cus, hipDeviceAttributeMultiprocessorCount, dev);
    hipOccupancyMaxActiveBlocksPerMultiprocessor(&per_cu, k_mega, NT, 0);
    if (per_cu > 2) per_cu = 2;
    grid_blocks = cus * per_cu;
  }
  void* args[] = {&P};
  hipError_t e = hipLaunchCooperativeKernel((void*)k_mega, dim3(grid_blocks), dim3(NT), args, 0, stream);
  if (e != hipSuccess) fprintf(stderr, "cooperative launch failed: %s (grid %d)\n", hipGetErrorString(e), grid_blocks);
#else
  const int G = 512;
  k_init<<<G, NT, 0, stream>>>(P);
  for (int l = 0; l < DEPTH; ++l) {
    k_phase<0><<<G, NT, 0, stream>>>(P, l);
    k_phase<1><<<G, NT, 0, stream>>>(P, l);
    k_phase<2><<<G, NT, 0, stream>>>(P, l);
    k_phase<3><<<G, NT, 0, stream>>>(P, l);
    k_phase<4><<<G, NT, 0, stream>>>(P, l);
    k_phase<5><<<G, NT, 0, stream>>>(P, l);
    k_phase<6><<<G, NT, 0, stream>>>(P, l);
    k_phase<7><<<G, NT, 0, stream>>>(P, l);
    k_phase<8><<<G, NT, 0, stream>>>(P, l);
    k_phase<9><<<G, NT, 0, stream>>>(P, l);
    k_phase<10><<<G, NT, 0, stream>>>(P, l);
  }
  k_final<<<G, NT, 0, stream>>>(P);
#endif
}
```

Baseline: 20.01 ms.

## Dynamic work queue for scan phases, vectorize prep, packed f2 recurrences

Scan phases 3 and 5 now pull work units from a global atomic counter, replacing the fixed per-block loops, so mLSTM, GLA and S5 chunk work is balanced dynamically across blocks. The prep phase is vectorized to process 8- or 4-wide elements, and the rotary inverse frequencies become constants instead of powf calls. The mLSTM, GLA and S5 inner recurrences use packed float2 math, and S5 stages u as f32 in two halves. The p2 phases rotate their starting block, and probe hooks are added but disabled. The atomic counters must be reset in init, and the queue adds two block barriers per unit.

Result: faster. 18.05 ms (-9.8%).

```diff
diff --git a/kernel.hip b/kernel.hip
--- a/kernel.hip
+++ b/kernel.hip
@@ -7,18 +7,20 @@
 #ifndef MEGA
 #define MEGA 1
 #endif
+#define PROBE 0
 
 #define NT 256
 typedef unsigned short ushort_t;
 using bf16x8 = __attribute__((ext_vector_type(8))) short;
 using f32x4 = __attribute__((ext_vector_type(4))) float;
 using f32x16 = __attribute__((ext_vector_type(16))) float;
+typedef float f2 __attribute__((ext_vector_type(2)));
 
 constexpr int B_ = 2, SEQ = 16384, CTX = 256, TOK = SEQ + CTX, NTOK = B_ * TOK, DM = 1024, DEPTH = 4;
 constexpr int IND = 2864, INDP = 2944, DFF = 4096, NCH = 130;
 constexpr int MLST_SZ = 4224;
 constexpr int GLST_SZ = 2112;
-constexpr int SMEM_BYTES = 66 * 1024;
+constexpr int SMEM_BYTES = 66 * 1024 + 16;
 
 constexpr int ZC_S5U = 0, ZC_MLQ = 256, ZC_MLK = 512, ZC_MLV = 768, ZC_MLO = 1024, ZC_MLG = 1280;
 constexpr int ZC_DAQ = 1296, ZC_DAK = 1552, ZC_DAV = 1808;
@@ -44,6 +46,7 @@
   float* s5st;
   float* glast;
   ushort_t* vt;
+  unsigned* qctr;
 };
 
 __device__ __forceinline__ int ltid() { int t = threadIdx.x; asm volatile("" : "+v"(t)); return t; }
@@ -77,6 +80,7 @@
 
 __device__ void phase_init(const Params& P, int bid, int nblk, char* smem) {
   const int tid = ltid();
+  if (bid == 0 && tid < 2 * DEPTH) P.qctr[tid] = 0u;
   size_t total4 = (size_t)NTOK * 256;
   for (size_t i = (size_t)bid * NT + tid; i < total4; i += (size_t)nblk * NT) {
     int r = (int)(i >> 8), c4 = (int)(i & 255);
@@ -270,53 +274,81 @@
 
 __device__ void phase_prep(const Params& P, int l, int bid, int nblk) {
   const size_t gtid = (size_t)bid * NT + ltid(), gstride = (size_t)nblk * NT;
-  for (size_t idx = gtid; idx < (size_t)NTOK * 512; idx += gstride) {
-    int r = (int)(idx >> 9), c = (int)(idx & 511);
-    int t = r % TOK;
-    const float* cw = P.ml_conv_w + (size_t)l * 3 * 512;
-    float x0 = bf2f(P.z[(size_t)r * IND + ZC_MLQ + c]);
-    float y = cw[512 + c] * x0 + P.ml_conv_b[l * 512 + c];
-    if (t != 0 && t != CTX) y += cw[c] * bf2f(P.z[(size_t)(r - 1) * IND + ZC_MLQ + c]);
-    if (t != CTX - 1 && t != TOK - 1) y += cw[1024 + c] * bf2f(P.z[(size_t)(r + 1) * IND + ZC_MLQ + c]);
-    float s = y * sigmoidf_(y);
-    if (c >= 256) s *= 0.125f;
-    P.mlqk[(size_t)r * 512 + c] = f2bf(s);
-  }
-  for (size_t idx = gtid; idx < (size_t)NTOK * 256; idx += gstride) {
-    int r = (int)(idx >> 8), dk = (int)(idx & 255);
-    int d = dk >> 7, kk = dk & 127;
+  for (size_t idx = gtid; idx < (size_t)NTOK * 64; idx += gstride) {
+    const int r = (int)(idx >> 6), c = (int)(idx & 63) * 8;
+    const int t = r % TOK;
+    const float* cw = P.ml_conv_w + (size_t)l * 3 * 512 + c;
+    const float* cb = P.ml_conv_b + l * 512 + c;
+    float x0[8], xm[8], xp[8];
+    unpack8(*(const uint4*)(P.z + (size_t)r * IND + ZC_MLQ + c), x0);
+    const bool hp = (t != 0 && t != CTX), hn = (t != CTX - 1 && t != TOK - 1);
+    if (hp) unpack8(*(const uint4*)(P.z + (size_t)(r - 1) * IND + ZC_MLQ + c), xm);
+    if (hn) unpack8(*(const uint4*)(P.z + (size_t)(r + 1) * IND + ZC_MLQ + c), xp);
+    float o[8];
+    const float sc = (c >= 256) ? 0.125f : 1.f;
+#pragma unroll
+    for (int e = 0; e < 8; ++e) {
+      float y = cw[512 + e] * x0[e] + cb[e];
+      if (hp) y += cw[e] * xm[e];
+      if (hn) y += cw[1024 + e] * xp[e];
+      o[e] = y * sigmoidf_(y) * sc;
+    }
+    *(uint4*)(P.mlqk + (size_t)r * 512 + c) = make_uint4(pack2(o[0], o[1]), pack2(o[2], o[3]), pack2(o[4], o[5]), pack2(o[6], o[7]));
+  }
+  for (size_t idx = gtid; idx < (size_t)NTOK * 64; idx += gstride) {
+    const int r = (int)(idx >> 6), dk = (int)(idx & 63) * 4;
+    const int d = dk >> 7, kk = dk & 127;
     const float* W = P.gla_alpha_w + ((size_t)(l * 2 + d) * 16) * 128 + kk;
-    const float* a = P.gates + (size_t)r * 48 + 16 + d * 16;
-    float v = P.gla_alpha_b[(l * 2 + d) * 128 + kk];
-#pragma unroll
-    for (int rr = 0; rr < 16; ++rr) v += a[rr] * W[rr * 128];
-    float la = logsigmoidf_(v) * (1.f / 16.f);
-    P.alpha[(size_t)r * 256 + dk] = __expf(la);
+    const float4* a4 = (const float4*)(P.gates + (size_t)r * 48 + 16 + d * 16);
+    float4 v = *(const float4*)(P.gla_alpha_b + (l * 2 + d) * 128 + kk);
+#pragma unroll
+    for (int q = 0; q < 4; ++q) {
+      const float4 a = a4[q];
+      const float av[4] = {a.x, a.y, a.z, a.w};
+#pragma unroll
+      for (int e = 0; e < 4; ++e) {
+        const float4 w = *(const float4*)(W + (q * 4 + e) * 128);
+        v.x += av[e] * w.x; v.y += av[e] * w.y; v.z += av[e] * w.z; v.w += av[e] * w.w;
+      }
+    }
+    float4 o;
+    o.x = __expf(logsigmoidf_(v.x) * (1.f / 16.f)); o.y = __expf(logsigmoidf_(v.y) * (1.f / 16.f));
+    o.z = __expf(logsigmoidf_(v.z) * (1.f / 16.f)); o.w = __expf(logsigmoidf_(v.w) * (1.f / 16.f));
+    *(float4*)(P.alpha + (size_t)r * 256 + dk) = o;
   }
   const float qscale = 0.17677669529663687f;
-  for (size_t idx = gtid; idx < (size_t)NTOK * 256; idx += gstride) {
-    int r = (int)(idx >> 8), rem = (int)(idx & 255);
-    int which = rem >> 7, hm = (rem >> 4) & 7, i = rem & 15;
-    int t = r % TOK;
-    unsigned* p = (unsigned*)(P.z + (size_t)r * IND + (which ? ZC_DAK : ZC_DAQ) + hm * 32 + 2 * i);
-    unsigned u = *p;
-    float x1 = __uint_as_float(u << 16), x2 = __uint_as_float(u & 0xffff0000u);
-    float o1 = x1, o2 = x2;
+  for (size_t idx = gtid; idx < (size_t)NTOK * 64; idx += gstride) {
+    const int r = (int)(idx >> 6), rem = (int)(idx & 63);
+    const int which = rem >> 5, hm = (rem >> 2) & 7, quad = rem & 3;
+    const int t = r % TOK;
+    uint4* p = (uint4*)(P.z + (size_t)r * IND + (which ? ZC_DAK : ZC_DAQ) + hm * 32 + quad * 8);
+    float x[8];
+    unpack8(*p, x);
     if (t >= CTX) {
-      int tl = t - CTX;
-      float posv = (i < 8) ? (float)(tl >> 6) : (float)(tl & 63);
-      float inv = powf(10000.f, -(float)(i & 7) * 0.125f);
-      float ang = posv * inv;
-      float cs = cosf(ang), sn = sinf(ang);
-      o1 = x1 * cs - x2 * sn;
-      o2 = x1 * sn + x2 * cs;
-    }
-    if (!which) { o1 *= qscale; o2 *= qscale; }
-    *p = pack2(o1, o2);
-  }
-}
-
-struct S5Par { float lbr, lbi; float bbr[16], bbi[16]; };
+      const int tl = t - CTX;
+      const float posv = (quad < 2) ? (float)(tl >> 6) : (float)(tl & 63);
+      const int f0 = (quad & 1) * 4;
+#pragma unroll
+      for (int e = 0; e < 4; ++e) {
+        const int f = f0 + e;
+        const float inv = f == 0 ? 1.f : f == 1 ? 0.31622776601683794f : f == 2 ? 0.1f : f == 3 ? 0.031622776601683794f
+                        : f == 4 ? 0.01f : f == 5 ? 0.0031622776601683794f : f == 6 ? 0.001f : 0.00031622776601683794f;
+        const float ang = posv * inv;
+        const float cs = cosf(ang), sn = sinf(ang);
+        const float x1 = x[2 * e], x2 = x[2 * e + 1];
+        x[2 * e] = x1 * cs - x2 * sn;
+        x[2 * e + 1] = x1 * sn + x2 * cs;
+      }
+    }
+    if (!which) {
+#pragma unroll
+      for (int e = 0; e < 8; ++e) x[e] *= qscale;
+    }
+    *p = make_uint4(pack2(x[0], x[1]), pack2(x[2], x[3]), pack2(x[4], x[5]), pack2(x[6], x[7]));
+  }
+}
+
+struct S5Par { float lbr, lbi; f2 bb[16]; };
 __device__ __forceinline__ void s5_params(const Params& P, int l, int d, int g, int p, S5Par& q) {
   int gi = (l * 2 + d) * 16 + g, idx = gi * 64 + p;
   float lre = P.s5_lam_re[idx], lim = P.s5_lam_im[idx];
@@ -329,45 +361,47 @@
 #pragma unroll
   for (int h = 0; h < 16; ++h) {
     float br = P.s5_b_re[(size_t)idx * 16 + h], bi = P.s5_b_im[(size_t)idx * 16 + h];
-    q.bbr[h] = fr_ * br - fi_ * bi;
-    q.bbi[h] = fr_ * bi + fi_ * br;
-  }
-}
-__device__ __forceinline__ void s5_stage_u(const Params& P, int b, int g, int j, int d, int lane, ushort_t* us) {
-#pragma unroll
-  for (int q = 0; q < 2; ++q) {
-    int s = lane * 2 + q;
-    int nl = d == 0 ? s : 127 - s;
-    const uint4* src = (const uint4*)(P.z + (size_t)(b * TOK + j * 128 + nl) * IND + ZC_S5U + g * 16);
-    uint4 v0 = src[0], v1 = src[1];
-    *(uint4*)(us + s * 16) = v0;
-    *(uint4*)(us + s * 16 + 8) = v1;
-  }
-}
-__device__ void phase_s5_p1(const Params& P, int l, int bid, int nblk, char* smem) {
+    q.bb[h] = f2{fr_ * br - fi_ * bi, fr_ * bi + fi_ * br};
+  }
+}
+__device__ __forceinline__ void s5_stage_u(const Params& P, int b, int g, int j, int d, int hf, int lane, float* us) {
+  const int s = hf * 64 + lane;
+  const int nl = d == 0 ? s : 127 - s;
+  const uint4* src = (const uint4*)(P.z + (size_t)(b * TOK + j * 128 + nl) * IND + ZC_S5U + g * 16);
+  float f[16];
+  unpack8(src[0], f); unpack8(src[1], f + 8);
+  float4* dst = (float4*)(us + lane * 16);
+  dst[0] = make_float4(f[0], f[1], f[2], f[3]); dst[1] = make_float4(f[4], f[5], f[6], f[7]);
+  dst[2] = make_float4(f[8], f[9], f[10], f[11]); dst[3] = make_float4(f[12], f[13], f[14], f[15]);
+}
+__device__ __forceinline__ void s5_step(const S5Par& q, const float* up, float& hr, float& hi) {
+  const float4* u4 = (const float4*)up;
+  f2 bu = {0.f, 0.f};
+#pragma unroll
+  for (int k = 0; k < 4; ++k) {
+    float4 u = u4[k];
+    bu += q.bb[4 * k + 0] * f2{u.x, u.x}; bu += q.bb[4 * k + 1] * f2{u.y, u.y};
+    bu += q.bb[4 * k + 2] * f2{u.z, u.z}; bu += q.bb[4 * k + 3] * f2{u.w, u.w};
+  }
+  float nr = q.lbr * hr - q.lbi * hi + bu.x;
+  float ni = q.lbr * hi + q.lbi * hr + bu.y;
+  hr = nr; hi = ni;
+}
+__device__ void unit_s5_p1(const Params& P, int l, int unit, char* smem) {
   const int wid = ltid() >> 6, lane = ltid() & 63;
-  ushort_t* us = (ushort_t*)smem + wid * 2048;
-  const int nitems = B_ * 2 * 16 * NCH;
-  for (int base = bid * 4; base < nitems; base += nblk * 4) {
-    int item = base + wid;
+  float* us = (float*)smem + wid * 1024;
+  {
+    int item = unit * 4 + wid;
     int c = item % NCH, g = (item / NCH) % 16, d = (item / (NCH * 16)) % 2, b = item / (NCH * 32);
     int j = dir_chunk(d, c);
     S5Par q;
     s5_params(P, l, d, g, lane, q);
-    __syncthreads();
-    s5_stage_u(P, b, g, j, d, lane, us);
-    __syncthreads();
     float hr = 0.f, hi = 0.f;
-    for (int s = 0; s < 128; ++s) {
-      float u[16];
-      unpack8(*(const uint4*)(us + s * 16), u);
-      unpack8(*(const uint4*)(us + s * 16 + 8), u + 8);
-      float bur = 0.f, bui = 0.f;
-#pragma unroll
-      for (int h = 0; h < 16; ++h) { bur += q.bbr[h] * u[h]; bui += q.bbi[h] * u[h]; }
-      float nr = q.lbr * hr - q.lbi * hi + bur;
-      float ni = q.lbr * hi + q.lbi * hr + bui;
-      hr = nr; hi = ni;
+    for (int hf = 0; hf < 2; ++hf) {
+      __syncthreads();
+      s5_stage_u(P, b, g, j, d, hf, lane, us);
+      __syncthreads();
+      for (int s = 0; s < 64; ++s) s5_step(q, us + s * 16, hr, hi);
     }
     float2* st = (float2*)(P.s5st + (size_t)item * 128);
     st[lane] = make_float2(hr, hi);
@@ -375,7 +409,7 @@
 }
 __device__ void phase_s5_p2(const Params& P, int l, int bid, int nblk) {
   const int wid = ltid() >> 6, lane = ltid() & 63;
-  for (int it = bid * 4 + wid; it < B_ * 2 * 16; it += nblk * 4) {
+  for (int it = ((bid + nblk - 388 % nblk) % nblk) * 4 + wid; it < B_ * 2 * 16; it += nblk * 4) {
     int g = it % 16, d = (it / 16) % 2;
     int gi = (l * 2 + d) * 16 + g, idx = gi * 64 + lane;
     float lre = P.s5_lam_re[idx], lim = P.s5_lam_im[idx];
@@ -401,7 +435,7 @@
   }
 }
 template <int DIR>
-__device__ __forceinline__ void s5_p3_dir(const Params& P, int l, int b, int g, int j, int lane, ushort_t* us, ushort_t* hs, float* ys) {
+__device__ __forceinline__ void s5_p3_dir(const Params& P, int l, int b, int g, int j, int lane, float* us, ushort_t* hs, float* ys) {
   const int fr = lane & 15, fq = lane >> 4;
   const int c = dir_chunk(DIR, j);
   S5Par q;
@@ -422,26 +456,20 @@
   }
   float2 st = ((const float2*)(P.s5st + (size_t)(((b * 2 + DIR) * 16 + g) * NCH + c) * 128))[lane];
   float hr = st.x, hi = st.y;
-  __syncthreads();
-  s5_stage_u(P, b, g, j, DIR, lane, us);
-  __syncthreads();
   const int col = g * 16 + fr;
   const float dsk = P.s5_d[l * 256 + col];
 #pragma unroll 1
   for (int sbi = 0; sbi < 8; ++sbi) {
     const int nsb = DIR == 0 ? sbi : 7 - sbi;
+    if ((sbi & 3) == 0) {
+      __syncthreads();
+      s5_stage_u(P, b, g, j, DIR, sbi >> 2, lane, us);
+      __syncthreads();
+    }
     for (int tii = 0; tii < 16; ++tii) {
-      const int s = sbi * 16 + tii;
+      const int s = (sbi & 3) * 16 + tii;
       const int tin = DIR == 0 ? tii : 15 - tii;
-      float u[16];
-      unpack8(*(const uint4*)(us + s * 16), u);
-      unpack8(*(const uint4*)(us + s * 16 + 8), u + 8);
-      float bur = 0.f, bui = 0.f;
-#pragma unroll
-      for (int h = 0; h < 16; ++h) { bur += q.bbr[h] * u[h]; bui += q.bbi[h] * u[h]; }
-      float nr = q.lbr * hr - q.lbi * hi + bur;
-      float ni = q.lbr * hi + q.lbi * hr + bui;
-      hr = nr; hi = ni;
+      s5_step(q, us + s * 16, hr, hi);
       *(unsigned*)(hs + tin * 136 + 2 * lane) = pack2(hr, hi);
     }
     __syncthreads();
@@ -469,14 +497,13 @@
     __syncthreads();
   }
 }
-__device__ void phase_s5_p3(const Params& P, int l, int bid, int nblk, char* smem) {
+__device__ void unit_s5_p3(const Params& P, int l, int unit, char* smem) {
   const int wid = ltid() >> 6, lane = ltid() & 63;
-  ushort_t* us = (ushort_t*)smem + wid * 2048;
+  float* us = (float*)smem + wid * 1024;
   ushort_t* hs = (ushort_t*)smem + 4 * 2048 + wid * (16 * 136);
   float* ys = (float*)(smem + 16384 + 17408) + wid * 2048;
-  const int nitems = B_ * 16 * NCH;
-  for (int base = bid * 4; base < nitems; base += nblk * 4) {
-    int item = base + wid;
+  {
+    int item = unit * 4 + wid;
     int j = item % NCH, g = (item / NCH) % 16, b = item / (NCH * 16);
     s5_p3_dir<0>(P, l, b, g, j, lane, us, hs, ys);
     s5_p3_dir<1>(P, l, b, g, j, lane, us, hs, ys);
@@ -519,18 +546,17 @@
   }
 }
 #define ML_WAVE_LDS (3 * 1024 + 32)
-__device__ void phase_ml_p1(const Params& P, int l, int bid, int nblk, char* smem) {
+__device__ void unit_ml_p1(const Params& P, int l, int unit, char* smem) {
   const int wid = ltid() >> 6, lane = ltid() & 63;
   float* ks = (float*)smem + wid * ML_WAVE_LDS;
   float* qs = ks + 1024; float* vs = qs + 1024; float* gs = vs + 1024;
-  const int nitems = B_ * 4 * 2 * NCH;
-  for (int base = bid * 4; base < nitems; base += nblk * 4) {
-    int item = base + wid;
+  {
+    int item = unit * 4 + wid;
     int c = item % NCH, d = (item / NCH) % 2, h = (item / (NCH * 2)) % 4, b = item / (NCH * 8);
     int j = dir_chunk(d, c);
-    float C[64];
-#pragma unroll
-    for (int k = 0; k < 64; ++k) C[k] = 0.f;
+    f2 C[32];
+#pragma unroll
+    for (int k = 0; k < 32; ++k) C[k] = f2{0.f, 0.f};
     float n = 0.f, m = -INFINITY, bsum = 0.f;
     for (int sb = 0; sb < 8; ++sb) {
       __syncthreads();
@@ -542,20 +568,21 @@
         float mn = fmaxf(lf + m, ig);
         float a = __expf(lf + m - mn), sc = __expf(ig - mn);
         m = mn; bsum += lf;
-        float sv = sc * vv;
+        const float sv = sc * vv;
+        const f2 a2 = {a, a}, s2 = {sv, sv};
         const float4* k4 = (const float4*)(ks + ti * 64);
 #pragma unroll
         for (int k = 0; k < 16; ++k) {
           float4 kv = k4[k];
-          C[4 * k + 0] = a * C[4 * k + 0] + sv * kv.x; C[4 * k + 1] = a * C[4 * k + 1] + sv * kv.y;
-          C[4 * k + 2] = a * C[4 * k + 2] + sv * kv.z; C[4 * k + 3] = a * C[4 * k + 3] + sv * kv.w;
+          C[2 * k] = a2 * C[2 * k] + s2 * f2{kv.x, kv.y};
+          C[2 * k + 1] = a2 * C[2 * k + 1] + s2 * f2{kv.z, kv.w};
         }
         n = a * n + sc * ks[ti * 64 + lane];
       }
     }
     float* st = P.mlst + (size_t)item * MLST_SZ;
 #pragma unroll
-    for (int k = 0; k < 64; ++k) st[k * 64 + lane] = C[k];
+    for (int k = 0; k < 32; ++k) { st[(2 * k) * 64 + lane] = C[k].x; st[(2 * k + 1) * 64 + lane] = C[k].y; }
     st[4096 + lane] = n;
     if (lane == 0) { st[4160] = m; st[4161] = bsum; }
   }
@@ -587,19 +614,18 @@
     }
   }
 }
-__device__ void phase_ml_p3(const Params& P, int l, int bid, int nblk, char* smem) {
+__device__ void unit_ml_p3(const Params& P, int l, int unit, char* smem) {
   const int wid = ltid() >> 6, lane = ltid() & 63;
   float* ks = (float*)smem + wid * ML_WAVE_LDS;
   float* qs = ks + 1024; float* vs = qs + 1024; float* gs = vs + 1024;
-  const int nitems = B_ * 4 * 2 * NCH;
-  for (int base = bid * 4; base < nitems; base += nblk * 4) {
-    int item = base + wid;
+  {
+    int item = unit * 4 + wid;
     int c = item % NCH, d = (item / NCH) % 2, h = (item / (NCH * 2)) % 4, b = item / (NCH * 8);
     int j = dir_chunk(d, c);
     const float* st = P.mlst + (size_t)item * MLST_SZ;
-    float C[64];
-#pragma unroll
-    for (int k = 0; k < 64; ++k) C[k] = st[k * 64 + lane];
+    f2 C[32];
+#pragma unroll
+    for (int k = 0; k < 32; ++k) C[k] = f2{st[(2 * k) * 64 + lane], st[(2 * k + 1) * 64 + lane]};
     float n = st[4096 + lane], m = st[4162];
     ushort_t* outp = d == 0 ? (P.mix + 256 + h * 64 + lane) : (P.z + ZC_MLQ + h * 64 + lane);
     const size_t ostride = d == 0 ? DM : IND;
@@ -613,20 +639,22 @@
         float mn = fmaxf(lf + m, ig);
         float a = __expf(lf + m - mn), sc = __expf(ig - mn);
         m = mn;
-        float sv = sc * vv;
+        const float sv = sc * vv;
+        const f2 a2 = {a, a}, s2 = {sv, sv};
         const float4* k4 = (const float4*)(ks + ti * 64);
         const float4* q4 = (const float4*)(qs + ti * 64);
-        float num0 = 0.f, num1 = 0.f, num2 = 0.f, num3 = 0.f;
+        f2 numa = {0.f, 0.f}, numb = {0.f, 0.f};
 #pragma unroll
         for (int k = 0; k < 16; ++k) {
           float4 kv = k4[k], qv = q4[k];
-          C[4 * k + 0] = a * C[4 * k + 0] + sv * kv.x; C[4 * k + 1] = a * C[4 * k + 1] + sv * kv.y;
-          C[4 * k + 2] = a * C[4 * k + 2] + sv * kv.z; C[4 * k + 3] = a * C[4 * k + 3] + sv * kv.w;
-          num0 += C[4 * k + 0] * qv.x; num1 += C[4 * k + 1] * qv.y; num2 += C[4 * k + 2] * qv.z; num3 += C[4 * k + 3] * qv.w;
+          C[2 * k] = a2 * C[2 * k] + s2 * f2{kv.x, kv.y};
+          C[2 * k + 1] = a2 * C[2 * k + 1] + s2 * f2{kv.z, kv.w};
+          numa += C[2 * k] * f2{qv.x, qv.y};
+          numb += C[2 * k + 1] * f2{qv.z, qv.w};
         }
         n = a * n + sc * ks[ti * 64 + lane];
         float den = wave_sum(n * qs[ti * 64 + lane]);
-        float hv = ((num0 + num1) + (num2 + num3)) / fmaxf(fabsf(den), __expf(-m));
+        float hv = ((numa.x + numa.y) + (numb.x + numb.y)) / fmaxf(fabsf(den), __expf(-m));
         int sl = sb * 16 + ti;
         int nl = d == 0 ? sl : 127 - sl;
         size_t r = (size_t)(b * TOK + j * 128 + nl);
@@ -669,45 +697,45 @@
     dst[2] = make_float4(f[8], f[9], f[10], f[11]); dst[3] = make_float4(f[12], f[13], f[14], f[15]);
   }
 }
-__device__ void phase_gl_p1(const Params& P, int bid, int nblk, char* smem) {
+__device__ void unit_gl_p1(const Params& P, int unit, char* smem) {
   const int wid = ltid() >> 6, lane = ltid() & 63;
   float* ks = (float*)smem + wid * GL_WAVE_LDS;
   float* qs = ks + 512; float* as = qs + 512; float* vs = as + 512;
-  const int nitems = B_ * 4 * 2 * NCH;
-  for (int base = bid * 4; base < nitems; base += nblk * 4) {
-    int item = base + wid;
+  {
+    int item = unit * 4 + wid;
     int c = item % NCH, d = (item / NCH) % 2, h = (item / (NCH * 2)) % 4, b = item / (NCH * 8);
     int j = dir_chunk(d, c);
-    float S[32];
-#pragma unroll
-    for (int k = 0; k < 32; ++k) S[k] = 0.f;
+    f2 S[16];
+#pragma unroll
+    for (int k = 0; k < 16; ++k) S[k] = f2{0.f, 0.f};
     float ap = 1.f;
     for (int sb = 0; sb < 8; ++sb) {
       __syncthreads();
       gl_stage(P, b, h, d, j, sb, lane, ks, qs, as, vs, false);
       __syncthreads();
       for (int ti = 0; ti < 16; ++ti) {
-        float vv = vs[ti * 64 + lane];
+        const float vv = vs[ti * 64 + lane];
+        const f2 v2 = {vv, vv};
         const float4* k4 = (const float4*)(ks + ti * 32);
         const float4* a4 = (const float4*)(as + ti * 32);
 #pragma unroll
         for (int k = 0; k < 8; ++k) {
           float4 kv = k4[k], av = a4[k];
-          S[4 * k + 0] = av.x * S[4 * k + 0] + kv.x * vv; S[4 * k + 1] = av.y * S[4 * k + 1] + kv.y * vv;
-          S[4 * k + 2] = av.z * S[4 * k + 2] + kv.z * vv; S[4 * k + 3] = av.w * S[4 * k + 3] + kv.w * vv;
+          S[2 * k] = f2{av.x, av.y} * S[2 * k] + f2{kv.x, kv.y} * v2;
+          S[2 * k + 1] = f2{av.z, av.w} * S[2 * k + 1] + f2{kv.z, kv.w} * v2;
         }
         ap *= as[ti * 32 + (lane & 31)];
       }
     }
     float* st = P.glast + (size_t)item * GLST_SZ;
 #pragma unroll
-    for (int k = 0; k < 32; ++k) st[k * 64 + lane] = S[k];
+    for (int k = 0; k < 16; ++k) { st[(2 * k) * 64 + lane] = S[k].x; st[(2 * k + 1) * 64 + lane] = S[k].y; }
     if (lane < 32) st[2048 + lane] = ap;
   }
 }
 __device__ void phase_gl_p2(const Params& P, int bid, int nblk) {
   const int wid = ltid() >> 6, lane = ltid() & 63;
-  for (int it = bid * 4 + wid; it < 16 * 32; it += nblk * 4) {
+  for (int it = ((bid + nblk - 260 % nblk) % nblk) * 4 + wid; it < 16 * 32; it += nblk * 4) {
     int bhd = it / 32, slab = it % 32;
     int e = slab * 64 + lane;
     float st = 0.f;
@@ -728,19 +756,18 @@
     }
   }
 }
-__device__ void phase_gl_p3(const Params& P, int bid, int nblk, char* smem) {
+__device__ void unit_gl_p3(const Params& P, int unit, char* smem) {
   const int wid = ltid() >> 6, lane = ltid() & 63;
   float* ks = (float*)smem + wid * GL_WAVE_LDS;
   float* qs = ks + 512; float* as = qs + 512; float* vs = as + 512;
-  const int nitems = B_ * 4 * 2 * NCH;
-  for (int base = bid * 4; base < nitems; base += nblk * 4) {
-    int item = base + wid;
+  {
+    int item = unit * 4 + wid;
     int c = item % NCH, d = (item / NCH) % 2, h = (item / (NCH * 2)) % 4, b = item / (NCH * 8);
     int j = dir_chunk(d, c);
     const float* st = P.glast + (size_t)item * GLST_SZ;
-    float S[32];
-#pragma unroll
-    for (int k = 0; k < 32; ++k) S[k] = st[k * 64 + lane];
+    f2 S[16];
+#pragma unroll
+    for (int k = 0; k < 16; ++k) S[k] = f2{st[(2 * k) * 64 + lane], st[(2 * k + 1) * 64 + lane]};
     ushort_t* outp = d == 0 ? (P.mix + 768 + h * 64 + lane) : (P.z + ZC_MLK + h * 64 + lane);
     const size_t ostride = d == 0 ? DM : IND;
     for (int sb = 0; sb < 8; ++sb) {
@@ -748,22 +775,24 @@
       gl_stage(P, b, h, d, j, sb, lane, ks, qs, as, vs, true);
       __syncthreads();
       for (int ti = 0; ti < 16; ++ti) {
-        float vv = vs[ti * 64 + lane];
+        const float vv = vs[ti * 64 + lane];
+        const f2 v2 = {vv, vv};
         const float4* k4 = (const float4*)(ks + ti * 32);
         const float4* a4 = (const float4*)(as + ti * 32);
         const float4* q4 = (const float4*)(qs + ti * 32);
-        float o0 = 0.f, o1 = 0.f, o2 = 0.f, o3 = 0.f;
+        f2 oa = {0.f, 0.f}, ob = {0.f, 0.f};
 #pragma unroll
         for (int k = 0; k < 8; ++k) {
           float4 kv = k4[k], av = a4[k], qv = q4[k];
-          S[4 * k + 0] = av.x * S[4 * k + 0] + kv.x * vv; S[4 * k + 1] = av.y * S[4 * k + 1] + kv.y * vv;
-          S[4 * k + 2] = av.z * S[4 * k + 2] + kv.z * vv; S[4 * k + 3] = av.w * S[4 * k + 3] + kv.w * vv;
-          o0 += qv.x * S[4 * k + 0]; o1 += qv.y * S[4 * k + 1]; o2 += qv.z * S[4 * k + 2]; o3 += qv.w * S[4 * k + 3];
+          S[2 * k] = f2{av.x, av.y} * S[2 * k] + f2{kv.x, kv.y} * v2;
+          S[2 * k + 1] = f2{av.z, av.w} * S[2 * k + 1] + f2{kv.z, kv.w} * v2;
+          oa += f2{qv.x, qv.y} * S[2 * k];
+          ob += f2{qv.z, qv.w} * S[2 * k + 1];
         }
         int sl = sb * 16 + ti;
         int nl = d == 0 ? sl : 127 - sl;
         size_t r = (size_t)(b * TOK + j * 128 + nl);
-        outp[r * ostride] = f2bf((o0 + o1) + (o2 + o3));
+        outp[r * ostride] = f2bf((oa.x + oa.y) + (ob.x + ob.y));
       }
     }
   }
@@ -982,18 +1011,39 @@
 }
 
 constexpr int NPH = 11;
+__device__ __forceinline__ int next_unit(unsigned* ctr, char* smem) {
+  int* sh = (int*)(smem + SMEM_BYTES - 16);
+  __syncthreads();
+  if (ltid() == 0) *sh = (int)atomicAdd(ctr, 1u);
+  __syncthreads();
+  return *sh;
+}
 __device__ __forceinline__ void run_phase(const Params& P, int l, int ph, int bid, int nblk, char* smem) {
   bid = launder_s(bid); nblk = launder_s(nblk); l = launder_s(l);
   switch (ph) {
     case 0: phase_convw(P, l, bid, nblk, smem); phase_norm(P, l, 0, bid, nblk); break;
     case 1: gemm_phase<G_ZIN>(P, l, P.h, P.wt_in, DM, INDP / 128, bid, nblk, smem); break;
     case 2: phase_vt(P, bid, nblk, smem); phase_prep(P, l, bid, nblk); break;
-    case 3: phase_s5_p1(P, l, bid, nblk, smem); __syncthreads(); phase_ml_p1(P, l, bid, nblk, smem); __syncthreads();
-            phase_gl_p1(P, bid, nblk, smem); break;
+    case 3:
+      for (;;) {
+        const int u = next_unit(P.qctr + l * 2, smem);
+        if (u >= 520 + 520 + 2080) break;
+        if (u < 520) unit_ml_p1(P, l, u, smem);
+        else if (u < 1040) unit_gl_p1(P, u - 520, smem);
+        else unit_s5_p1(P, l, u - 1040, smem);
+      }
+      break;
     case 4: phase_s5_p2(P, l, bid, nblk); phase_ml_p2(P, bid, nblk); phase_gl_p2(P, bid, nblk); __syncthreads();
             phase_attn(P, l, bid, nblk, smem); break;
-    case 5: phase_s5_p3(P, l, bid, nblk, smem); __syncthreads(); phase_ml_p3(P, l, bid, nblk, smem); __syncthreads();
-            phase_gl_p3(P, bid, nblk, smem); break;
+    case 5:
+      for (;;) {
+        const int u = next_unit(P.qctr + l * 2 + 1, smem);
+        if (u >= 520 + 520 + 1040) break;
+        if (u < 520) unit_ml_p3(P, l, u, smem);
+        else if (u < 1040) unit_gl_p3(P, u - 520, smem);
+        else unit_s5_p3(P, l, u - 1040, smem);
+      }
+      break;
     case 6: phase_finish(P, l, bid, nblk); __syncthreads(); gemm_phase<G_GLU>(P, l, P.s5g, P.glut, 256, 2, bid, nblk, smem); break;
     case 7: gemm_phase<G_WOUT>(P, l, P.mix, P.wt_out, DM, 8, bid, nblk, smem); break;
     case 8: phase_norm(P, l, 1, bid, nblk); break;
@@ -1013,6 +1063,13 @@
     for (int ph = 0; ph < NPH; ++ph) {
       run_phase(P, l, ph, bid, nblk, smem);
       grid.sync();
+#if PROBE == 1
+      if (ph == 4) { phase_attn(P, l, bid, nblk, smem); grid.sync(); }
+#elif PROBE == 2
+      if (ph == 1 || ph == 9) { run_phase(P, l, ph, bid, nblk, smem); grid.sync(); }
+#elif PROBE == 3
+      if (ph == 3 || ph == 5) { run_phase(P, l, ph, bid, nblk, smem); grid.sync(); }
+#endif
     }
   }
   phase_final(P, bid, nblk);
@@ -1053,6 +1110,7 @@
   P.s5g = (ushort_t*)take((size_t)NTOK * 256 * 2);
   P.mlst = (float*)take((size_t)B_ * 4 * 2 * NCH * MLST_SZ * 4);
   P.mod = (float*)take((size_t)DEPTH * 3 * 6144 * 4);
+  P.qctr = (unsigned*)take(256);
   if (off > ws_size) { fprintf(stderr, "ws too small: need %zu have %zu\n", off, ws_size); return; }
   char* o = (char*)d_out;
   size_t ooff = 0;
```
